# Performance work log

Hardware: AMD Instinct MI355X
Metric: run time of the kernel (lower is better)

The kernel has to match this reference:

```python
"""Hybrid bidirectional encoder trunk (DEPTH layers) applied to two request groups with shared weights.

Inputs: x_prompt (BATCH, SEQ, D_MODEL), x_sample (DEC_BATCH, DEC_SEQ, D_MODEL), then the weights.
Outputs: (y_prompt (BATCH, SEQ, D_MODEL), y_sample (DEC_BATCH, DEC_SEQ, D_MODEL)).

Per layer (sandwich RMSNorm around every sub-layer):
  x += 1/2 * post(SwiGLU_1(pre(x)))
  x += post(Mixer(pre(x)))   Mixer = parallel {bidirectional RG-LRU, bidirectional S5, dilated window attention}
  x += 1/2 * post(SwiGLU_2(pre(x)))
"""
import math
import numpy as np
import jax
import jax.numpy as jnp
from jax import lax

D_MODEL = 2048
BATCH = 4
SEQ = 2048
DEPTH = 2
DEC_BATCH = 1
DEC_SEQ = 16384

LRU_WIDTH = D_MODEL // 2
LRU_BLOCKS = 16
LRU_BLOCK_W = LRU_WIDTH // LRU_BLOCKS
LRU_CONV_W = 4
LRU_C = 8.0
S5_WIDTH = D_MODEL // 2
S5_GROUP_CH = 16
S5_GROUPS = S5_WIDTH // S5_GROUP_CH
S5_STATE = 64
HEAD_DIM = 64
ATT_GROUPS = ((128, 1), (512, 4), (2048, 16))
N_ATT_GROUPS = 3
ATT_WIDTH = 3 * D_MODEL // 4
ATT_HEADS = ATT_WIDTH // HEAD_DIM
HEADS_PER_GROUP = ATT_HEADS // N_ATT_GROUPS
ATT_OUT = HEADS_PER_GROUP * HEAD_DIM
Q_BLOCK = 128
REL_BUCKETS = 32
REL_MAX_DIST = 1024
D_FF = 11 * D_MODEL // 4
N_NORMS = 6
N_IN = 2 * LRU_WIDTH + S5_WIDTH + 3 * ATT_WIDTH + 3 * D_MODEL
RMS_EPS = 1e-6
NEG_INF = -1e30


def _t5_buckets(rel):
    half = REL_BUCKETS // 2
    max_exact = half // 2
    sign = (rel > 0).astype(np.int32) * half
    n = np.abs(rel)
    large = max_exact + (np.log(np.maximum(n, 1) / max_exact)
                         / np.log(REL_MAX_DIST / max_exact) * (half - max_exact)).astype(np.int32)
    large = np.minimum(large, half - 1)
    return sign + np.where(n < max_exact, n, large)


def _rmsnorm(x, g):
    x32 = x.astype(jnp.float32)
    y = x32 * lax.rsqrt(jnp.mean(x32 * x32, axis=-1, keepdims=True) + RMS_EPS)
    return (y * g.astype(jnp.float32)).astype(x.dtype)


def _swiglu(h, w1, w3, w2):
    return (jax.nn.silu(h @ w1) * (h @ w3)) @ w2


def _centred_dwconv(x, w, b):
    T = x.shape[1]
    left = LRU_CONV_W // 2
    xp = jnp.pad(x, ((0, 0), (left, LRU_CONV_W - 1 - left), (0, 0)))
    y = b
    for kk in range(LRU_CONV_W):
        y = y + xp[:, kk:kk + T] * w[kk]
    return y


def _linear_combine(e1, e2):
    a1, b1 = e1
    a2, b2 = e2
    return a1 * a2, a2 * b1 + b2


def _complex_combine(e1, e2):
    ar1, ai1, br1, bi1 = e1
    ar2, ai2, br2, bi2 = e2
    return (ar2 * ar1 - ai2 * ai1, ar2 * ai1 + ai2 * ar1,
            ar2 * br1 - ai2 * bi1 + br2, ar2 * bi1 + ai2 * br1 + bi2)


def _rglru_direction(xc, wa, ba, wx, bx, lam, reverse):
    B, T, W = xc.shape
    xb = xc.reshape(B, T, LRU_BLOCKS, LRU_BLOCK_W)
    r = jax.nn.sigmoid(jnp.einsum('btni,nij->btnj', xb, wa).reshape(B, T, W) + ba)
    i = jax.nn.sigmoid(jnp.einsum('btni,nij->btnj', xb, wx).reshape(B, T, W) + bx)
    log_a = -LRU_C * r * jax.nn.softplus(-lam.astype(jnp.float32))
    a = jnp.exp(log_a)
    b = jnp.sqrt(-jnp.expm1(2.0 * log_a)) * (i * xc)
    _, h = lax.associative_scan(_linear_combine, (a, b), axis=1, reverse=reverse)
    return h


def _s5_direction(u, lam_re, lam_im, log_dt, b_re, b_im, c_re, c_im, reverse):
    B, T, _ = u.shape
    lr = lam_re.astype(jnp.float32)
    li = lam_im.astype(jnp.float32)
    dt = jnp.exp(log_dt.astype(jnp.float32))[:, None]
    mag = jnp.exp(lr * dt)
    ar = mag * jnp.cos(li * dt)
    ai = mag * jnp.sin(li * dt)
    den = lr * lr + li * li
    cr = ((ar - 1.0) * lr + ai * li) / den
    ci = (ai * lr - (ar - 1.0) * li) / den
    bbr = cr[..., None] * b_re - ci[..., None] * b_im
    bbi = cr[..., None] * b_im + ci[..., None] * b_re
    ug = u.reshape(B, T, S5_GROUPS, S5_GROUP_CH)
    bur = jnp.einsum('btgc,gpc->btgp', ug, bbr)
    bui = jnp.einsum('btgc,gpc->btgp', ug, bbi)
    arb = jnp.broadcast_to(ar, bur.shape)
    aib = jnp.broadcast_to(ai, bur.shape)
    _, _, xr, xi = lax.associative_scan(_complex_combine, (arb, aib, bur, bui), axis=1, reverse=reverse)
    y = jnp.einsum('btgp,gcp->btgc', xr, c_re) - jnp.einsum('btgp,gcp->btgc', xi, c_im)
    return y.reshape(B, T, S5_WIDTH)


def _dilated_attention(q, k, v, rel_bias):
    B, T, H, Dh = q.shape
    n_blk = T // Q_BLOCK
    q = q * (HEAD_DIM ** -0.5)
    specs = []
    for g, (window, dil) in enumerate(ATT_GROUPS):
        n_side = (window // 2) // dil
        offs = dil * np.arange(-n_side, n_side + 1)
        hs = slice(g * HEADS_PER_GROUP, (g + 1) * HEADS_PER_GROUP)
        bias = rel_bias[_t5_buckets(offs)][:, hs].T.astype(jnp.float32)
        specs.append((offs, bias, q[:, :, hs], k[:, :, hs], v[:, :, hs]))

    def block(i):
        pos = i * Q_BLOCK + jnp.arange(Q_BLOCK)
        outs, lses = [], []
        for offs, bias, qg, kg, vg in specs:
            idx = pos[:, None] + offs[None, :]
            valid = (idx >= 0) & (idx < T)
            idx = jnp.clip(idx, 0, T - 1)
            qb = lax.dynamic_slice_in_dim(qg, i * Q_BLOCK, Q_BLOCK, axis=1)
            kb = jnp.take(kg, idx, axis=1)
            vb = jnp.take(vg, idx, axis=1)
            s = jnp.einsum('bqhd,bqjhd->bhqj', qb, kb).astype(jnp.float32) + bias[None, :, None, :]
            s = jnp.where(valid[None, None], s, NEG_INF)
            lse = jax.nn.logsumexp(s, axis=-1)
            p = jnp.exp(s - lse[..., None])
            outs.append(jnp.einsum('bhqj,bqjhd->bqhd', p, vb.astype(jnp.float32)))
            lses.append(lse)
        wts = jnp.transpose(jax.nn.softmax(jnp.stack(lses, axis=-1), axis=-1), (0, 2, 1, 3))
        o = jnp.sum(jnp.stack(outs, axis=-1) * wts[..., None, :], axis=-1)
        return o.reshape(B, Q_BLOCK, ATT_OUT).astype(q.dtype)

    y = lax.map(block, jnp.arange(n_blk))
    return jnp.transpose(y, (1, 0, 2, 3)).reshape(B, T, ATT_OUT)


def _mixer(h, w_in, conv_w, conv_b, lru_wa, lru_ba, lru_wx, lru_bx, lru_L,
           lam_re, lam_im, log_dt, b_re, b_im, c_re, c_im, s5_d, glu_w, glu_b,
           w_br_lru, w_br_s5, w_br_att, w_out, rel_bias):
    B, T, _ = h.shape
    z = h @ w_in
    cuts = np.cumsum([LRU_WIDTH, LRU_WIDTH, S5_WIDTH, ATT_WIDTH, ATT_WIDTH, ATT_WIDTH, D_MODEL, D_MODEL])
    xl, gl, u, q, k, v, ga, gb, gc = jnp.split(z, [int(c) for c in cuts], axis=-1)
    xc = _centred_dwconv(xl, conv_w, conv_b).astype(jnp.float32)
    y_lru = (_rglru_direction(xc, lru_wa[0], lru_ba[0], lru_wx[0], lru_bx[0], lru_L[0], False)
             + _rglru_direction(xc, lru_wa[1], lru_ba[1], lru_wx[1], lru_bx[1], lru_L[1], True))
    y_lru = y_lru.astype(h.dtype) * jax.nn.gelu(gl)
    u32 = u.astype(jnp.float32)
    y = (_s5_direction(u32, lam_re[0], lam_im[0], log_dt[0], b_re[0], b_im[0], c_re[0], c_im[0], False)
         + _s5_direction(u32, lam_re[1], lam_im[1], log_dt[1], b_re[1], b_im[1], c_re[1], c_im[1], True)
         + s5_d * u32)
    y1 = jax.nn.gelu(y)
    y_s5 = (y1 * jax.nn.sigmoid(y1 @ glu_w + glu_b)).astype(h.dtype)
    y_att = _dilated_attention(q.reshape(B, T, ATT_HEADS, HEAD_DIM), k.reshape(B, T, ATT_HEADS, HEAD_DIM),
                               v.reshape(B, T, ATT_HEADS, HEAD_DIM), rel_bias)
    m = (jax.nn.sigmoid(ga) * (y_lru @ w_br_lru)
         + jax.nn.sigmoid(gb) * (y_s5 @ w_br_s5)
         + jax.nn.sigmoid(gc) * (y_att @ w_br_att))
    return m @ w_out


def _trunk(x, params):
    (norm_g, w_in, lru_conv_w, lru_conv_b, lru_wa, lru_ba, lru_wx, lru_bx, lru_L,
     s5_lam_re, s5_lam_im, s5_log_dt, s5_b_re, s5_b_im, s5_c_re, s5_c_im, s5_d, s5_glu_w, s5_glu_b,
     rel_bias, w_br_lru, w_br_s5, w_br_att, w_out, ffn_w1, ffn_w3, ffn_w2) = params
    for l in range(DEPTH):
        g = norm_g[l]
        h = _rmsnorm(x, g[0])
        x = x + 0.5 * _rmsnorm(_swiglu(h, ffn_w1[l, 0], ffn_w3[l, 0], ffn_w2[l, 0]), g[1])
        h = _rmsnorm(x, g[2])
        mix = _mixer(h, w_in[l], lru_conv_w[l], lru_conv_b[l], lru_wa[l], lru_ba[l], lru_wx[l], lru_bx[l], lru_L[l],
                     s5_lam_re[l], s5_lam_im[l], s5_log_dt[l], s5_b_re[l], s5_b_im[l], s5_c_re[l], s5_c_im[l],
                     s5_d[l], s5_glu_w[l], s5_glu_b[l], w_br_lru[l], w_br_s5[l], w_br_att[l], w_out[l], rel_bias)
        x = x + _rmsnorm(mix, g[3])
        h = _rmsnorm(x, g[4])
        x = x + 0.5 * _rmsnorm(_swiglu(h, ffn_w1[l, 1], ffn_w3[l, 1], ffn_w2[l, 1]), g[5])
    return x


def setup_inputs(seed: int = 0) -> dict:
    key = jax.random.key(seed)
    ks = jax.random.split(key, 32)
    f32 = jnp.float32
    L, D = DEPTH, D_MODEL

    def nrm(k, shape, scale):
        return jax.random.normal(k, shape, f32) * scale

    x_prompt = nrm(ks[0], (BATCH, SEQ, D), 1.0)
    x_sample = nrm(ks[1], (DEC_BATCH, DEC_SEQ, D), 1.0)
    norm_g = 1.0 + nrm(ks[2], (L, N_NORMS, D), 0.02)
    w_in = nrm(ks[3], (L, D, N_IN), D ** -0.5)
    lru_conv_w = nrm(ks[4], (L, LRU_CONV_W, LRU_WIDTH), LRU_CONV_W ** -0.5)
    lru_conv_b = nrm(ks[5], (L, LRU_WIDTH), 0.01)
    lru_wa = nrm(ks[6], (L, 2, LRU_BLOCKS, LRU_BLOCK_W, LRU_BLOCK_W), LRU_BLOCK_W ** -0.5)
    lru_ba = nrm(ks[7], (L, 2, LRU_WIDTH), 0.01)
    lru_wx = nrm(ks[8], (L, 2, LRU_BLOCKS, LRU_BLOCK_W, LRU_BLOCK_W), LRU_BLOCK_W ** -0.5)
    lru_bx = nrm(ks[9], (L, 2, LRU_WIDTH), 0.01)
    a_init = jax.random.uniform(ks[10], (L, 2, LRU_WIDTH), f32, 0.9, 0.999) ** (1.0 / LRU_C)
    lru_L = jnp.log(a_init) - jnp.log1p(-a_init)
    n_idx = jnp.arange(S5_STATE, dtype=f32)
    s5_lam_re = -0.5 + nrm(ks[11], (L, 2, S5_GROUPS, S5_STATE), 0.02)
    s5_lam_im = jnp.pi * n_idx + nrm(ks[12], (L, 2, S5_GROUPS, S5_STATE), 0.02)
    s5_log_dt = jax.random.uniform(ks[13], (L, 2, S5_GROUPS), f32, math.log(1e-3), math.log(1e-1))
    s5_b_re = nrm(ks[14], (L, 2, S5_GROUPS, S5_STATE, S5_GROUP_CH), (2 * S5_GROUP_CH) ** -0.5)
    s5_b_im = nrm(ks[15], (L, 2, S5_GROUPS, S5_STATE, S5_GROUP_CH), (2 * S5_GROUP_CH) ** -0.5)
    s5_c_re = nrm(ks[16], (L, 2, S5_GROUPS, S5_GROUP_CH, S5_STATE), 0.5)
    s5_c_im = nrm(ks[17], (L, 2, S5_GROUPS, S5_GROUP_CH, S5_STATE), 0.5)
    s5_d = nrm(ks[18], (L, S5_WIDTH), 1.0)
    s5_glu_w = nrm(ks[19], (L, S5_WIDTH, S5_WIDTH), S5_WIDTH ** -0.5)
    s5_glu_b = nrm(ks[20], (L, S5_WIDTH), 0.01)
    rel_bias = nrm(ks[21], (REL_BUCKETS, ATT_HEADS), 0.5)
    w_br_lru = nrm(ks[22], (L, LRU_WIDTH, D), LRU_WIDTH ** -0.5)
    w_br_s5 = nrm(ks[23], (L, S5_WIDTH, D), S5_WIDTH ** -0.5)
    w_br_att = nrm(ks[24], (L, ATT_OUT, D), ATT_OUT ** -0.5)
    w_out = nrm(ks[25], (L, D, D), D ** -0.5)
    ffn_w1 = nrm(ks[26], (L, 2, D, D_FF), D ** -0.5)
    ffn_w3 = nrm(ks[27], (L, 2, D, D_FF), D ** -0.5)
    ffn_w2 = nrm(ks[28], (L, 2, D_FF, D), D_FF ** -0.5)
    return {'x_prompt': x_prompt, 'x_sample': x_sample, 'norm_g': norm_g, 'w_in': w_in,
            'lru_conv_w': lru_conv_w, 'lru_conv_b': lru_conv_b, 'lru_wa': lru_wa, 'lru_ba': lru_ba,
            'lru_wx': lru_wx, 'lru_bx': lru_bx, 'lru_L': lru_L,
            's5_lam_re': s5_lam_re, 's5_lam_im': s5_lam_im, 's5_log_dt': s5_log_dt,
            's5_b_re': s5_b_re, 's5_b_im': s5_b_im, 's5_c_re': s5_c_re, 's5_c_im': s5_c_im,
            's5_d': s5_d, 's5_glu_w': s5_glu_w, 's5_glu_b': s5_glu_b, 'rel_bias': rel_bias,
            'w_br_lru': w_br_lru, 'w_br_s5': w_br_s5, 'w_br_att': w_br_att, 'w_out': w_out,
            'ffn_w1': ffn_w1, 'ffn_w3': ffn_w3, 'ffn_w2': ffn_w2}


def reference(x_prompt, x_sample, norm_g, w_in, lru_conv_w, lru_conv_b, lru_wa, lru_ba, lru_wx, lru_bx, lru_L,
              s5_lam_re, s5_lam_im, s5_log_dt, s5_b_re, s5_b_im, s5_c_re, s5_c_im, s5_d, s5_glu_w, s5_glu_b,
              rel_bias, w_br_lru, w_br_s5, w_br_att, w_out, ffn_w1, ffn_w3, ffn_w2):
    params = (norm_g, w_in, lru_conv_w, lru_conv_b, lru_wa, lru_ba, lru_wx, lru_bx, lru_L,
              s5_lam_re, s5_lam_im, s5_log_dt, s5_b_re, s5_b_im, s5_c_re, s5_c_im, s5_d, s5_glu_w, s5_glu_b,
              rel_bias, w_br_lru, w_br_s5, w_br_att, w_out, ffn_w1, ffn_w3, ffn_w2)
    y_prompt = _trunk(x_prompt, params)
    y_sample = _trunk(x_sample, params)
    return (y_prompt, y_sample)
```

## Files before the change

kernel.hip:

```cpp
#include <hip/hip_runtime.h>
#include <hip/hip_cooperative_groups.h>
#include <cstdio>
namespace cg = cooperative_groups;

#ifndef PROBE2
#define PROBE2 0
#endif
#define PREP(bit) for (int _r = 0; _r < (((PROBE2 >> (bit)) & 1) ? 2 : 1); ++_r)
#ifndef ONE_LAUNCH
#define ONE_LAUNCH 1
#endif

#define LAS __attribute__((address_space(3)))
typedef unsigned short bf16_t;
typedef short bf16x8 __attribute__((ext_vector_type(8)));
typedef float f32x4 __attribute__((ext_vector_type(4)));
typedef unsigned u32x4 __attribute__((ext_vector_type(4)));
typedef unsigned u32x2 __attribute__((ext_vector_type(2)));

constexpr int DM = 2048, MT = 24576, DFF = 5632, NSUB = MT / 16, NCHK = MT / 64;
constexpr float RMS_EPS = 1e-6f;
constexpr int LDS_BYTES = 147456;
constexpr int LDX = 2048 + 64;

constexpr size_t MiB = (size_t)1 << 20;
constexpr size_t SM_G = 0, SM_Y = 8 * MiB, SM_APOW = 24 * MiB, SM_BBAR = 26 * MiB, SM_KD = 27 * MiB, SM_LWT = 29 * MiB,
                 SM_SA = 30 * MiB, SM_SH = 33 * MiB, SM_CIN = 36 * MiB, SM_LSE = 39 * MiB, SM_RS = 41 * MiB + 512 * 1024, SM_BAR = 41 * MiB + 768 * 1024;
constexpr size_t WS_W = 42 * MiB, WS_H = 122 * MiB, WS_BIG = 222 * MiB, WS_END = 918 * MiB;
constexpr size_t B_XL = WS_BIG, B_GL = WS_BIG + 48 * MiB, B_A2 = WS_BIG + 96 * MiB, B_Q = WS_BIG + 192 * MiB, B_K = WS_BIG + 264 * MiB,
                 B_V = WS_BIG + 336 * MiB, B_GA = WS_BIG + 408 * MiB, B_GB = WS_BIG + 504 * MiB, B_GC = WS_BIG + 600 * MiB;
constexpr size_t B_HID = WS_BIG, B_Y = B_GA, B_Y1 = B_K, B_YATT = B_K + 48 * MiB, B_M = B_A2;
constexpr size_t O_S = 0, O_YS5 = 96 * MiB;
constexpr size_t W_13 = 0, W_2 = (size_t)11264 * LDX;
constexpr size_t W_IN = 0, W_GLU = (size_t)13824 * LDX, W_BRL = W_GLU + 1048576, W_BRS = W_BRL + 2097152, W_BRA = W_BRS + 2097152, W_OUT = W_BRA + 1048576;

struct Params { const float* in[29]; float* out; unsigned char* ws; int ph_lo, ph_hi; };

__device__ const unsigned char BUCKET[3][132] = {
 {11,11,11,11,11,11,11,11,11,11,11,11,11,11,11,10,10,10,10,10,10,10,10,10,10,10,10,10,10,10,10,10,10,10,10,10,10,10,9,9,9,9,9,9,9,9,9,9,9,9,8,8,8,8,8,8,8,7,6,5,4,3,2,1,0,17,18,19,20,21,22,23,24,24,24,24,24,24,24,25,25,25,25,25,25,25,25,25,25,25,25,26,26,26,26,26,26,26,26,26,26,26,26,26,26,26,26,26,26,26,26,26,26,26,27,27,27,27,27,27,27,27,27,27,27,27,27,27,27,0,0,0},
 {13,13,13,13,13,13,13,13,13,13,13,13,13,13,13,13,13,13,13,13,13,13,13,12,12,12,12,12,12,12,12,12,12,12,12,12,12,12,12,12,12,12,11,11,11,11,11,11,11,11,11,11,10,10,10,10,10,10,9,9,9,8,8,4,0,20,24,24,25,25,25,26,26,26,26,26,26,27,27,27,27,27,27,27,27,27,27,28,28,28,28,28,28,28,28,28,28,28,28,28,28,28,28,28,28,28,29,29,29,29,29,29,29,29,29,29,29,29,29,29,29,29,29,29,29,29,29,29,29,0,0,0},
 {15,15,15,15,15,15,15,15,15,15,15,15,15,15,15,15,15,15,15,15,15,15,15,15,15,15,15,15,15,15,14,14,14,14,14,14,14,14,14,14,14,14,14,14,14,13,13,13,13,13,13,13,13,13,12,12,12,12,12,11,11,10,10,9,0,25,26,26,27,27,28,28,28,28,28,29,29,29,29,29,29,29,29,29,30,30,30,30,30,30,30,30,30,30,30,30,30,30,30,31,31,31,31,31,31,31,31,31,31,31,31,31,31,31,31,31,31,31,31,31,31,31,31,31,31,31,31,31,31,0,0,0}};

__device__ __forceinline__ unsigned cvt_pk_bf16(float lo, float hi) { unsigned r; asm("v_cvt_pk_bf16_f32 %0, %1, %2" : "=v"(r) : "v"(lo), "v"(hi)); return r; }
__device__ __forceinline__ bf16_t f2bf(float f) { return (bf16_t)(cvt_pk_bf16(f, 0.f) & 0xffffu); }
__device__ __forceinline__ float bf2f(bf16_t b) { return __uint_as_float(((unsigned)b) << 16); }
__device__ __forceinline__ float bflo(unsigned w) { return __uint_as_float(w << 16); }
__device__ __forceinline__ float bfhi(unsigned w) { return __uint_as_float(w & 0xffff0000u); }
__device__ __forceinline__ float sigm(float x) { return __builtin_amdgcn_rcpf(1.0f + __expf(-x)); }
__device__ __forceinline__ float silu(float x) { return x * sigm(x); }
__device__ __forceinline__ float gelu_t(float x) { return x * sigm(1.5957691216057308f * (x + 0.044715f * x * x * x)); }
__device__ __forceinline__ float wave_sum(float v) {
#pragma unroll
    for (int o = 32; o >= 1; o >>= 1) v += __shfl_xor(v, o);
    return v;
}

__device__ __forceinline__ int ltid() { int t = threadIdx.x; asm volatile("" : "+v"(t)); return t; }
__device__ __forceinline__ int lbid() { int b = blockIdx.x; asm volatile("" : "+s"(b)); return b; }

typedef float f32x2 __attribute__((ext_vector_type(2)));
__device__ __forceinline__ f32x2 exp2_2(f32x2 v) { f32x2 r; r.x = __builtin_amdgcn_exp2f(v.x); r.y = __builtin_amdgcn_exp2f(v.y); return r; }
__device__ __forceinline__ f32x2 rcp_2(f32x2 v) { f32x2 r; r.x = __builtin_amdgcn_rcpf(v.x); r.y = __builtin_amdgcn_rcpf(v.y); return r; }
__device__ __forceinline__ f32x2 swiglu2(f32x2 a, f32x2 b, float rn, float r2) { const f32x2 q = rcp_2(exp2_2(a * rn) + 1.0f); return (a * b) * (q * r2); }
__device__ __forceinline__ f32x2 gelu2(f32x2 v) { const f32x2 z = v * ((v * v) * (-0.10294324f) + (-2.3022082f)); return v * rcp_2(exp2_2(z) + 1.0f); }
__device__ __forceinline__ f32x2 sigm2(f32x2 a, float rn) { return rcp_2(exp2_2(a * rn) + 1.0f); }

constexpr int BM = 256, BK = 64, HALF = 128, HTB = HALF * BK * 2, NXCD = 8, WGM = 8;
__device__ __forceinline__ int lds_byte(int r, int c) { const int st = (r >> 4) * 2 + (c >> 5), rr = r & 15, cc = c & 31, ob = rr * 64 + cc * 2; return st * 1024 + (ob ^ (((ob >> 9) & 1) << 5)); }
__device__ __forceinline__ void stage_rc(int b, int& R, int& C) { const int st = b / 1024, sb = b % 1024, swz = sb ^ (((sb >> 9) & 1) << 5); R = (st >> 1) * 16 + swz / 64; C = (st & 1) * 32 + (swz % 64) / 2; }
__device__ __forceinline__ int perm32(int rho) { const int n = rho >> 4, i = rho & 15; return 8 * (i >> 2) + 4 * n + (i & 3); }

struct Unit { int pm, pn, b; };
struct Gemm { const bf16_t* A; const bf16_t* Bt; int lda, ldb, K, nM, nN, nb; size_t sA, sB; };
struct Order {
    int nM, nN, nwg, tot, G, c, nb;
    __device__ void init(const Gemm& g, int G_, int c_) { nM = g.nM; nN = g.nN; nwg = nM * nN; nb = g.nb; tot = nwg * nb; G = G_; c = c_; }
    __device__ bool next(int i, Unit& u) const {
        const long L = (long)i * G + c; if (L >= tot) return false;
        if (nb > 1) { const int b = (int)(L / nwg), rem = (int)(L % nwg); u.b = b; u.pm = rem % nM; u.pn = rem / nM; return true; }
        int wgid = (int)L; { const int q = nwg / NXCD, r = nwg % NXCD, xcd = wgid % NXCD, off = wgid / NXCD; wgid = (xcd < r ? xcd * (q + 1) : r * (q + 1) + (xcd - r) * q) + off; }
        const int nig = WGM * nN, gid = wgid / nig, fm = gid * WGM, gsz = (nM - fm) < WGM ? (nM - fm) : WGM;
        u.pm = fm + ((wgid % nig) % gsz); u.pn = (wgid % nig) / gsz; u.b = 0; return true;
    }
};

template <class Epi>
__device__ __forceinline__ void gemm_phase(LAS unsigned char* lds, const Gemm g, const Epi& E) {
    Order S; S.init(g, (int)gridDim.x, lbid());
    const int tid = ltid(), wid = __builtin_amdgcn_readfirstlane(tid >> 6), lane = tid & 63, wr = wid >> 2, wc = wid & 3, fr = lane & 15, fq = lane >> 4;
    const int K = g.K, nt = K / BK;
    unsigned voffA[2], voffB[2];
#pragma unroll
    for (int i = 0; i < 2; ++i) { int R, C; stage_rc(tid * 16 + i * 8192, R, C); const int Rb = Epi::PERM ? ((R & ~31) + perm32(R & 31)) : R;
        voffA[i] = (unsigned)(R * g.lda + C) * 2u; voffB[i] = (unsigned)(Rb * g.ldb + C) * 2u; }
    const size_t kstep = (size_t)(BK * 2);
    const size_t hstepA = (size_t)HALF * g.lda * 2, hstepB = (size_t)HALF * g.ldb * 2;
    const size_t tstepA = 2 * hstepA, tstepB = 2 * hstepB;
    const unsigned ldsw = (unsigned)wid * 1024u;
    const int aoff = lds_byte(wr * 64 + fr, fq * 8), boff = lds_byte(wc * 32 + fr, fq * 8);
#define PG8_SA(b, h) (((b) * 2 + (h)) * HTB)
#define PG8_SB(b, h) ((4 + (b) * 2 + (h)) * HTB)
#define PG8_STAGE(bufoff, gbase, voff) do { _Pragma("unroll") for (int _i = 0; _i < 2; ++_i) \
        __builtin_amdgcn_global_load_lds((const unsigned*)((const char*)(gbase) + (voff)[_i]), (LAS unsigned*)(lds + (bufoff) + ldsw + _i * 8192), 16, 0, 0); } while (0)
#define PG8_LDA(dst, b, h) do { _Pragma("unroll") for (int m = 0; m < 4; ++m) _Pragma("unroll") for (int k = 0; k < 2; ++k) dst[m][k] = *(const LAS bf16x8*)(lds + PG8_SA(b, h) + aoff + m * 2048 + k * 1024); } while (0)
#define PG8_LDB(dst, b, h) do { _Pragma("unroll") for (int n = 0; n < 2; ++n) _Pragma("unroll") for (int k = 0; k < 2; ++k) dst[n][k] = *(const LAS bf16x8*)(lds + PG8_SB(b, h) + boff + n * 2048 + k * 1024); } while (0)
#define PG8_MMA(ai, bj, At, Bt) do { __builtin_amdgcn_s_setprio(1); _Pragma("unroll") for (int m = 0; m < 4; ++m) _Pragma("unroll") for (int n = 0; n < 2; ++n) _Pragma("unroll") for (int k = 0; k < 2; ++k) \
        acc[ai][bj][m][n] = __builtin_amdgcn_mfma_f32_16x16x32_bf16(Bt[n][k], At[m][k], acc[ai][bj][m][n], 0, 0, 0); __builtin_amdgcn_s_setprio(0); } while (0)
#define PG8_WAIT_V(n) asm volatile("s_waitcnt vmcnt(" #n ")" ::: "memory")
#define PG8_WAIT_L(n) asm volatile("s_waitcnt lgkmcnt(" #n ")" ::: "memory")
#define PG8_BAR __builtin_amdgcn_s_barrier()
#define PG8_SCHED __builtin_amdgcn_sched_barrier(0)
    Unit cur, nxt; int ui = 0;
    if (!S.next(0, cur)) return;
    f32x4 acc[2][2][4][2];
#pragma unroll
    for (int a = 0; a < 2; ++a)
#pragma unroll
        for (int b = 0; b < 2; ++b)
#pragma unroll
            for (int m = 0; m < 4; ++m)
#pragma unroll
                for (int n = 0; n < 2; ++n) acc[a][b][m][n] = (f32x4){0.f, 0.f, 0.f, 0.f};
    bf16x8 At[4][2], B0[2][2], B1[2][2];
    const char* cA = (const char*)(g.A + (size_t)cur.b * g.sA) + (size_t)cur.pm * tstepA; const char* cB = (const char*)(g.Bt + (size_t)cur.b * g.sB) + (size_t)cur.pn * tstepB;
    PG8_STAGE(PG8_SB(0, 0), cB, voffB); PG8_STAGE(PG8_SA(0, 0), cA, voffA); PG8_STAGE(PG8_SB(0, 1), cB + hstepB, voffB); PG8_STAGE(PG8_SA(0, 1), cA + hstepA, voffA);
    if (wr == 1) PG8_BAR;
    PG8_WAIT_V(4); PG8_BAR;
    PG8_STAGE(PG8_SB(1, 0), cB + kstep, voffB); PG8_STAGE(PG8_SA(1, 0), cA + kstep, voffA); PG8_STAGE(PG8_SB(1, 1), cB + hstepB + kstep, voffB);
    PG8_WAIT_V(6); PG8_BAR;
    for (;;) {
        const bool has_next = S.next(ui + 1, nxt);
        const char* nA = has_next ? (const char*)(g.A + (size_t)nxt.b * g.sA) + (size_t)nxt.pm * tstepA : cA; const char* nB = has_next ? (const char*)(g.Bt + (size_t)nxt.b * g.sB) + (size_t)nxt.pn * tstepB : cB;
        for (int t = 0; t < nt; t += 2) {
            const bool last = (t == nt - 2);
            const char* a1 = cA + (size_t)(t + 1) * kstep;
            const char* a2 = last ? nA : cA + (size_t)(t + 2) * kstep; const char* b2 = last ? nB : cB + (size_t)(t + 2) * kstep;
            const char* a3 = a2 + kstep; const char* b3 = b2 + kstep;
            PG8_LDB(B0, 0, 0); PG8_SCHED; PG8_LDA(At, 0, 0); PG8_STAGE(PG8_SA(1, 1), a1 + hstepA, voffA);
            PG8_WAIT_L(8); PG8_BAR; PG8_WAIT_L(0); PG8_MMA(0, 0, At, B0); PG8_BAR; PG8_SCHED;
            PG8_LDB(B1, 0, 1); PG8_STAGE(PG8_SB(0, 0), b2, voffB);
            PG8_BAR; PG8_WAIT_L(0); PG8_MMA(0, 1, At, B1); PG8_BAR;
            PG8_LDA(At, 0, 1); PG8_STAGE(PG8_SA(0, 0), a2, voffA);
            PG8_BAR; PG8_WAIT_L(0); PG8_MMA(1, 0, At, B0); PG8_BAR; PG8_SCHED;
            PG8_STAGE(PG8_SB(0, 1), b2 + hstepB, voffB);
            PG8_WAIT_V(6); PG8_BAR; PG8_MMA(1, 1, At, B1); PG8_BAR;
            PG8_LDB(B0, 1, 0); PG8_SCHED; PG8_LDA(At, 1, 0); PG8_STAGE(PG8_SA(0, 1), a2 + hstepA, voffA);
            PG8_WAIT_L(8); PG8_BAR; PG8_WAIT_L(0); PG8_MMA(0, 0, At, B0); PG8_BAR; PG8_SCHED;
            PG8_LDB(B1, 1, 1); PG8_STAGE(PG8_SB(1, 0), b3, voffB);
            PG8_BAR; PG8_WAIT_L(0); PG8_MMA(0, 1, At, B1); PG8_BAR;
            PG8_LDA(At, 1, 1); PG8_STAGE(PG8_SA(1, 0), a3, voffA);
            PG8_BAR; PG8_WAIT_L(0); PG8_MMA(1, 0, At, B0); PG8_BAR; PG8_SCHED;
            PG8_STAGE(PG8_SB(1, 1), b3 + hstepB, voffB);
            PG8_WAIT_V(6); PG8_BAR; PG8_MMA(1, 1, At, B1); PG8_BAR;
        }
        E(acc, cur, wr, wc, fr, fq);
        if (!has_next) break;
#pragma unroll
        for (int a = 0; a < 2; ++a)
#pragma unroll
            for (int b = 0; b < 2; ++b)
#pragma unroll
                for (int m = 0; m < 4; ++m)
#pragma unroll
                    for (int n = 0; n < 2; ++n) acc[a][b][m][n] = (f32x4){0.f, 0.f, 0.f, 0.f};
        cur = nxt; cA = nA; cB = nB; ++ui;
    }
    PG8_WAIT_V(0);
    if (wr == 0) PG8_BAR;
    PG8_BAR;
#undef PG8_SA
#undef PG8_SB
#undef PG8_STAGE
#undef PG8_LDA
#undef PG8_LDB
#undef PG8_MMA
#undef PG8_WAIT_V
#undef PG8_WAIT_L
#undef PG8_BAR
#undef PG8_SCHED
}

typedef const f32x4 (&AccRef)[2][2][4][2];
__device__ __forceinline__ u32x4 pack8(f32x4 v0, f32x4 v1) { u32x4 w; w.x = cvt_pk_bf16(v0[0], v0[1]); w.y = cvt_pk_bf16(v0[2], v0[3]); w.z = cvt_pk_bf16(v1[0], v1[1]); w.w = cvt_pk_bf16(v1[2], v1[3]); return w; }
__device__ __forceinline__ void unpack8(u32x4 w, f32x4& v0, f32x4& v1) { v0 = (f32x4){bflo(w.x), bfhi(w.x), bflo(w.y), bfhi(w.y)}; v1 = (f32x4){bflo(w.z), bfhi(w.z), bflo(w.w), bfhi(w.w)}; }

struct EpiSwiglu {
    static constexpr bool PERM = true; bf16_t* O; const float* rs;
    __device__ __forceinline__ void operator()(AccRef acc, const Unit& u, int wr, int wc, int fr, int fq) const {
        const int row0 = u.pm * BM + wr * 64 + fr, col = u.pn * 128 + wc * 32 + 8 * fq;
#pragma unroll
        for (int ai = 0; ai < 2; ++ai)
#pragma unroll
            for (int m = 0; m < 4; ++m) {
                f32x4 v0, v1; const float r = rs[row0 + ai * HALF + m * 16], rn = r * -1.4426950408889634f, r2 = r * r;
                { const f32x4 a0 = acc[ai][0][m][0], a1 = acc[ai][0][m][1], b0 = acc[ai][1][m][0], b1 = acc[ai][1][m][1];
                  const f32x2 o0 = swiglu2((f32x2){a0[0], a0[1]}, (f32x2){b0[0], b0[1]}, rn, r2), o1 = swiglu2((f32x2){a0[2], a0[3]}, (f32x2){b0[2], b0[3]}, rn, r2);
                  const f32x2 o2 = swiglu2((f32x2){a1[0], a1[1]}, (f32x2){b1[0], b1[1]}, rn, r2), o3 = swiglu2((f32x2){a1[2], a1[3]}, (f32x2){b1[2], b1[3]}, rn, r2);
                  v0 = (f32x4){o0.x, o0.y, o1.x, o1.y}; v1 = (f32x4){o2.x, o2.y, o3.x, o3.y}; }
                *(u32x4*)(O + (size_t)(row0 + ai * HALF + m * 16) * DFF + col) = pack8(v0, v1);
            }
    }
};
struct EpiBf16 {
    static constexpr bool PERM = true; bf16_t* O; int ldc;
    __device__ __forceinline__ void operator()(AccRef acc, const Unit& u, int wr, int wc, int fr, int fq) const {
        const int row0 = u.pm * BM + wr * 64 + fr, col0 = u.pn * BM + wc * 32 + 8 * fq;
#pragma unroll
        for (int ai = 0; ai < 2; ++ai)
#pragma unroll
            for (int m = 0; m < 4; ++m)
#pragma unroll
                for (int bj = 0; bj < 2; ++bj)
                    *(u32x4*)(O + (size_t)(row0 + ai * HALF + m * 16) * ldc + col0 + bj * HALF) = pack8(acc[ai][bj][m][0], acc[ai][bj][m][1]);
    }
};
struct EpiWin {
    static constexpr bool PERM = true; unsigned char* ws; const float* rs;
    __device__ __forceinline__ void operator()(AccRef acc, const Unit& u, int wr, int wc, int fr, int fq) const {
        const int pn = u.pn; int act, ld, cb; size_t base;
        if (pn < 4) { act = 0; ld = 1024; cb = pn * 256; base = B_XL; }
        else if (pn < 8) { act = 1; ld = 1024; cb = (pn - 4) * 256; base = B_GL; }
        else if (pn < 12) { act = 2; ld = 0; cb = (pn - 8) * 256; base = B_A2; }
        else if (pn < 18) { act = 3; ld = 1536; cb = (pn - 12) * 256; base = B_Q; }
        else if (pn < 24) { act = 0; ld = 1536; cb = (pn - 18) * 256; base = B_K; }
        else if (pn < 30) { act = 0; ld = 1536; cb = (pn - 24) * 256; base = B_V; }
        else if (pn < 38) { act = 4; ld = 2048; cb = (pn - 30) * 256; base = B_GA; }
        else if (pn < 46) { act = 4; ld = 2048; cb = (pn - 38) * 256; base = B_GB; }
        else { act = 4; ld = 2048; cb = (pn - 46) * 256; base = B_GC; }
        bf16_t* O = (bf16_t*)(ws + base);
        const int row0 = u.pm * BM + wr * 64 + fr, col0 = cb + wc * 32 + 8 * fq;
#pragma unroll
        for (int ai = 0; ai < 2; ++ai)
#pragma unroll
            for (int m = 0; m < 4; ++m)
#pragma unroll
                for (int bj = 0; bj < 2; ++bj) {
                    const int row = row0 + ai * HALF + m * 16, col = col0 + bj * HALF;
                    const float r = rs[row]; f32x4 v0 = acc[ai][bj][m][0], v1 = acc[ai][bj][m][1];
                    if (act == 1) { v0 *= r; v1 *= r;
                        const f32x2 o0 = gelu2((f32x2){v0[0], v0[1]}), o1 = gelu2((f32x2){v0[2], v0[3]}), o2 = gelu2((f32x2){v1[0], v1[1]}), o3 = gelu2((f32x2){v1[2], v1[3]});
                        v0 = (f32x4){o0.x, o0.y, o1.x, o1.y}; v1 = (f32x4){o2.x, o2.y, o3.x, o3.y}; }
                    else if (act == 4) { const float rn = r * -1.4426950408889634f;
                        const f32x2 o0 = sigm2((f32x2){v0[0], v0[1]}, rn), o1 = sigm2((f32x2){v0[2], v0[3]}, rn), o2 = sigm2((f32x2){v1[0], v1[1]}, rn), o3 = sigm2((f32x2){v1[2], v1[3]}, rn);
                        v0 = (f32x4){o0.x, o0.y, o1.x, o1.y}; v1 = (f32x4){o2.x, o2.y, o3.x, o3.y}; }
                    else { const float rr = act == 3 ? r * 0.125f : r; v0 *= rr; v1 *= rr; }
                    size_t off;
                    if (act == 2) off = ((size_t)(col >> 4) * NSUB + (row >> 4)) * 512 + (row & 15) * 16 + (col & 15);
                    else off = (size_t)row * ld + col;
                    *(u32x4*)(O + off) = pack8(v0, v1);
                }
    }
};
struct EpiS {
    static constexpr bool PERM = false; float* S;
    __device__ __forceinline__ void operator()(AccRef acc, const Unit& u, int wr, int wc, int fr, int fq) const {
        const int row0 = u.pm * BM + wr * 64 + fr, col0 = wc * 32 + 4 * fq;
        float* base = S + (size_t)u.b * NSUB * 256;
#pragma unroll
        for (int ai = 0; ai < 2; ++ai)
#pragma unroll
            for (int m = 0; m < 4; ++m)
#pragma unroll
                for (int bj = 0; bj < 2; ++bj)
#pragma unroll
                    for (int n = 0; n < 2; ++n)
                        *(f32x4*)(base + (size_t)(row0 + ai * HALF + m * 16) * 256 + col0 + bj * HALF + n * 16) = acc[ai][bj][m][n];
    }
};
struct EpiY {
    static constexpr bool PERM = true; bf16_t* Y1;
    __device__ __forceinline__ void operator()(AccRef acc, const Unit& u, int wr, int wc, int fr, int fq) const {
        const int row0 = u.pm * BM + wr * 64 + fr, n0 = wc * 32 + 8 * fq;
#pragma unroll
        for (int ai = 0; ai < 2; ++ai)
#pragma unroll
            for (int m = 0; m < 4; ++m)
#pragma unroll
                for (int bj = 0; bj < 2; ++bj) {
                    const int j = row0 + ai * HALF + m * 16, nn = n0 + bj * HALF, tok = j * 16 + (nn >> 4);
                    f32x4 v0 = acc[ai][bj][m][0], v1 = acc[ai][bj][m][1];
#pragma unroll
                    for (int q = 0; q < 4; ++q) { v0[q] = gelu_t(v0[q]); v1[q] = gelu_t(v1[q]); }
                    *(u32x4*)(Y1 + (size_t)tok * 1024 + u.b * 16 + (nn & 15)) = pack8(v0, v1);
                }
    }
};
struct EpiGlu {
    static constexpr bool PERM = true; const bf16_t* Y1; bf16_t* O; const float* bias;
    __device__ __forceinline__ void operator()(AccRef acc, const Unit& u, int wr, int wc, int fr, int fq) const {
        const int row0 = u.pm * BM + wr * 64 + fr, col0 = u.pn * BM + wc * 32 + 8 * fq;
#pragma unroll
        for (int bj = 0; bj < 2; ++bj) {
            const int col = col0 + bj * HALF;
            const f32x4 b0 = *(const f32x4*)(bias + col), b1 = *(const f32x4*)(bias + col + 4);
#pragma unroll
            for (int ai = 0; ai < 2; ++ai)
#pragma unroll
                for (int m = 0; m < 4; ++m) {
                    const size_t off = (size_t)(row0 + ai * HALF + m * 16) * 1024 + col;
                    f32x4 y0, y1v; unpack8(*(const u32x4*)(Y1 + off), y0, y1v);
                    f32x4 v0 = acc[ai][bj][m][0] + b0, v1 = acc[ai][bj][m][1] + b1;
#pragma unroll
                    for (int q = 0; q < 4; ++q) { v0[q] = y0[q] * sigm(v0[q]); v1[q] = y1v[q] * sigm(v1[q]); }
                    *(u32x4*)(O + off) = pack8(v0, v1);
                }
        }
    }
};
template <bool FIRST> struct EpiMerge {
    static constexpr bool PERM = true; const bf16_t* Gt; bf16_t* Mo;
    __device__ __forceinline__ void operator()(AccRef acc, const Unit& u, int wr, int wc, int fr, int fq) const {
        const int row0 = u.pm * BM + wr * 64 + fr, col0 = u.pn * BM + wc * 32 + 8 * fq;
#pragma unroll
        for (int ai = 0; ai < 2; ++ai)
#pragma unroll
            for (int m = 0; m < 4; ++m)
#pragma unroll
                for (int bj = 0; bj < 2; ++bj) {
                    const size_t off = (size_t)(row0 + ai * HALF + m * 16) * 2048 + col0 + bj * HALF;
                    f32x4 g0, g1; unpack8(*(const u32x4*)(Gt + off), g0, g1);
                    f32x4 v0 = g0 * acc[ai][bj][m][0], v1 = g1 * acc[ai][bj][m][1];
                    if (!FIRST) { f32x4 p0, p1; unpack8(*(const u32x4*)(Mo + off), p0, p1); v0 += p0; v1 += p1; }
                    *(u32x4*)(Mo + off) = pack8(v0, v1);
                }
    }
};

__device__ void cvt_job(unsigned char* shm, const float* src, bf16_t* dst, int K, int N, int mode, const float* kscale = nullptr, int ldd = 0) {
    if (ldd == 0) ldd = K;
    bf16_t* T = (bf16_t*)shm;
    const int tid = ltid(), bid = lbid(), nkt = K / 64, nnt = N / 256, tot = nkt * nnt;
    for (int t = bid; t < tot; t += gridDim.x) {
        const int nti = t % nnt, kt = t / nnt;
        { const int k = tid >> 3, n8 = (tid & 7) * 8;
          const float* s = src + (size_t)(kt * 64 + k) * N + nti * 256 + n8; const float ks = kscale ? kscale[kt * 64 + k] : 1.0f;
          f32x4 v[8];
#pragma unroll
          for (int q = 0; q < 4; ++q) { v[2 * q] = *(const f32x4*)(s + q * 64); v[2 * q + 1] = *(const f32x4*)(s + q * 64 + 4); }
#pragma unroll
          for (int q = 0; q < 4; ++q)
#pragma unroll
              for (int j = 0; j < 4; ++j) { T[(q * 64 + n8 + j) * 72 + k] = f2bf(v[2 * q][j] * ks); T[(q * 64 + n8 + 4 + j) * 72 + k] = f2bf(v[2 * q + 1][j] * ks); } }
        __syncthreads();
#pragma unroll
        for (int q = 0; q < 4; ++q) { const int n = q * 64 + (tid >> 3), k8 = (tid & 7) * 8; const int nn = nti * 256 + n;
          const int drow = mode == 0 ? nn : ((nn >> 7) * 256 + (nn & 127) + (mode == 2 ? 128 : 0));
          *(u32x4*)(dst + (size_t)drow * ldd + kt * 64 + k8) = *(const u32x4*)(T + n * 72 + k8); }
        __syncthreads();
    }
}
__device__ void cvt_ffn(const Params& p, unsigned char* shm, int l, int sub) {
    bf16_t* W = (bf16_t*)(p.ws + WS_W); const size_t wo = (size_t)(l * 2 + sub) * DM * DFF;
    const float* gk = p.in[2] + (l * 6 + (sub ? 4 : 0)) * DM;
    cvt_job(shm, p.in[26] + wo, W + W_13, DM, DFF, 1, gk, LDX);
    cvt_job(shm, p.in[27] + wo, W + W_13, DM, DFF, 2, gk, LDX);
    cvt_job(shm, p.in[28] + wo, W + W_2, DFF, DM, 0);
}
__device__ void cvt_mixer(const Params& p, unsigned char* shm, int l) {
    bf16_t* W = (bf16_t*)(p.ws + WS_W);
    cvt_job(shm, p.in[3] + (size_t)l * DM * 13824, W + W_IN, DM, 13824, 0, p.in[2] + (l * 6 + 2) * DM, LDX);
    cvt_job(shm, p.in[19] + (size_t)l * 1024 * 1024, W + W_GLU, 1024, 1024, 0);
    cvt_job(shm, p.in[22] + (size_t)l * 1024 * DM, W + W_BRL, 1024, DM, 0);
    cvt_job(shm, p.in[23] + (size_t)l * 1024 * DM, W + W_BRS, 1024, DM, 0);
    cvt_job(shm, p.in[24] + (size_t)l * 512 * DM, W + W_BRA, 512, DM, 0);
    cvt_job(shm, p.in[25] + (size_t)l * DM * DM, W + W_OUT, DM, DM, 0);
}

__device__ void norm_rows(const Params& p, int mode, float scale, const float* gpost) {
    const int tid = ltid(), bid = lbid(), lane = tid & 63, wid = tid >> 6;
    bf16_t* X = (bf16_t*)(p.ws + WS_H); const bf16_t* Y = (const bf16_t*)(p.ws + B_Y); float* RS = (float*)(p.ws + SM_RS);
    for (int row = bid * 8 + wid; row < MT; row += gridDim.x * 8) {
        f32x4 xv[8];
        if (mode == 0) {
            const float* xr = row < 8192 ? p.in[0] + (size_t)row * DM : p.in[1] + (size_t)(row - 8192) * DM;
#pragma unroll
            for (int c = 0; c < 4; ++c) { xv[2 * c] = *(const f32x4*)(xr + (c * 64 + lane) * 8); xv[2 * c + 1] = *(const f32x4*)(xr + (c * 64 + lane) * 8 + 4); }
        } else {
            f32x4 yv[8]; float ss = 0.f;
#pragma unroll
            for (int c = 0; c < 4; ++c) { unpack8(*(const u32x4*)(X + (size_t)row * LDX + (c * 64 + lane) * 8), xv[2 * c], xv[2 * c + 1]); unpack8(*(const u32x4*)(Y + (size_t)row * DM + (c * 64 + lane) * 8), yv[2 * c], yv[2 * c + 1]); }
#pragma unroll
            for (int c = 0; c < 8; ++c) ss += yv[c][0] * yv[c][0] + yv[c][1] * yv[c][1] + yv[c][2] * yv[c][2] + yv[c][3] * yv[c][3];
            ss = wave_sum(ss);
            const float rs = rsqrtf(ss * (1.0f / DM) + RMS_EPS) * scale;
#pragma unroll
            for (int c = 0; c < 4; ++c) { const f32x4 g0 = *(const f32x4*)(gpost + (c * 64 + lane) * 8), g1 = *(const f32x4*)(gpost + (c * 64 + lane) * 8 + 4);
                xv[2 * c] += yv[2 * c] * g0 * rs; xv[2 * c + 1] += yv[2 * c + 1] * g1 * rs; }
        }
        if (mode == 2) {
#pragma unroll
            for (int c = 0; c < 4; ++c) { *(f32x4*)(p.out + (size_t)row * DM + (c * 64 + lane) * 8) = xv[2 * c]; *(f32x4*)(p.out + (size_t)row * DM + (c * 64 + lane) * 8 + 4) = xv[2 * c + 1]; }
        } else {
            float ss = 0.f;
#pragma unroll
            for (int c = 0; c < 8; ++c) ss += xv[c][0] * xv[c][0] + xv[c][1] * xv[c][1] + xv[c][2] * xv[c][2] + xv[c][3] * xv[c][3];
            ss = wave_sum(ss);
#pragma unroll
            for (int c = 0; c < 4; ++c) *(u32x4*)(X + (size_t)row * LDX + (c * 64 + lane) * 8) = pack8(xv[2 * c], xv[2 * c + 1]);
            if (lane == 0) RS[row] = rsqrtf(ss * (1.0f / DM) + RMS_EPS);
        }
    }
}

__device__ void s5_stage1(const Params& p, int l) {
    float2* Apow = (float2*)(p.ws + SM_APOW); float2* Bbar = (float2*)(p.ws + SM_BBAR);
    for (int idx = lbid() * 512 + ltid(); idx < 8192; idx += gridDim.x * 512) {
        const float lr = p.in[11][l * 8192 + idx], li = p.in[12][l * 8192 + idx], dt = expf(p.in[13][l * 128 + (idx >> 6)]);
        float ar = 1.f, ai = 0.f;
        for (int k = 0; k < 18; ++k) { const float mag = expf((float)k * lr * dt); float s, c; sincosf((float)k * li * dt, &s, &c); Apow[idx * 18 + k] = make_float2(mag * c, mag * s); if (k == 1) { ar = mag * c; ai = mag * s; } }
        const float den = lr * lr + li * li, cr = ((ar - 1.0f) * lr + ai * li) / den, ci = (ai * lr - (ar - 1.0f) * li) / den;
        for (int c = 0; c < 16; ++c) { const float br = p.in[14][(size_t)l * 131072 + idx * 16 + c], bi = p.in[15][(size_t)l * 131072 + idx * 16 + c];
            Bbar[idx * 16 + c] = make_float2(cr * br - ci * bi, cr * bi + ci * br); }
    }
}
__device__ void s5_stage2(const Params& p, int l) {
    const float2* Apow = (const float2*)(p.ws + SM_APOW); const float2* Bbar = (const float2*)(p.ws + SM_BBAR);
    float* Kd = (float*)(p.ws + SM_KD); bf16_t* Gm = (bf16_t*)(p.ws + SM_G); bf16_t* Ym = (bf16_t*)(p.ws + SM_Y); bf16_t* LWT = (bf16_t*)(p.ws + SM_LWT);
    const float* cre = p.in[16] + (size_t)l * 131072; const float* cim = p.in[17] + (size_t)l * 131072;
    const int gs = gridDim.x * 512, t0 = lbid() * 512 + ltid();
    for (int o = t0; o < 524288; o += gs) {
        const int c2 = o & 15, c = (o >> 4) & 15, k = (o >> 8) & 15, dg = o >> 12;
        float acc = 0.f;
        for (int pp = 0; pp < 64; ++pp) { const int sidx = dg * 64 + pp; const float2 A = Apow[sidx * 18 + k], Bb = Bbar[sidx * 16 + c2];
            const float Cr = cre[(dg * 16 + c) * 64 + pp], Ci = cim[(dg * 16 + c) * 64 + pp];
            const float abr = A.x * Bb.x - A.y * Bb.y, abi = A.x * Bb.y + A.y * Bb.x; acc += Cr * abr - Ci * abi; }
        Kd[o] = acc;
    }
    for (int o = t0; o < 64 * 65536; o += gs) {
        const int kk = o & 255, n = (o >> 8) & 255, g = o >> 16;
        { const int d = n >> 7, ri = (n >> 6) & 1, pp = n & 63, s = kk >> 4, c2 = kk & 15, e = d == 0 ? 15 - s : s; const int sidx = (d * 64 + g) * 64 + pp;
          const float2 A = Apow[sidx * 18 + e], Bb = Bbar[sidx * 16 + c2];
          Gm[o] = f2bf(ri ? A.x * Bb.y + A.y * Bb.x : A.x * Bb.x - A.y * Bb.y); }
        { const int tau = n >> 4, c = n & 15, d = kk >> 7, ri = (kk >> 6) & 1, pp = kk & 63, e = d == 0 ? tau + 1 : 16 - tau; const int sidx = (d * 64 + g) * 64 + pp;
          const float2 A = Apow[sidx * 18 + e]; const float Cr = cre[((d * 64 + g) * 16 + c) * 64 + pp], Ci = cim[((d * 64 + g) * 16 + c) * 64 + pp];
          Ym[((size_t)g * 256 + n) * 512 + 256 + kk] = f2bf(ri ? -(Cr * A.y + Ci * A.x) : Cr * A.x - Ci * A.y); }
    }
    for (int o = t0; o < 262144; o += gs) {
        const int i = o & 63, j = (o >> 6) & 63, n = (o >> 12) & 15, gate = (o >> 16) & 1, d = o >> 17;
        const float* src = gate ? p.in[8] : p.in[6];
        LWT[o] = f2bf(src[(size_t)((l * 2 + d) * 16 + n) * 4096 + i * 64 + j]);
    }
}
__device__ void s5_stage3(const Params& p, int l) {
    const float* Kd = (const float*)(p.ws + SM_KD); bf16_t* Ym = (bf16_t*)(p.ws + SM_Y); const float* Dk = p.in[18] + l * 1024;
    for (int o = lbid() * 512 + ltid(); o < 64 * 65536; o += gridDim.x * 512) {
        const int kk = o & 255, n = (o >> 8) & 255, g = o >> 16, s = kk >> 4, c2 = kk & 15, tau = n >> 4, c = n & 15;
        float v = 0.f;
        if (s <= tau) v += Kd[((0 * 64 + g) * 16 + (tau - s)) * 256 + c * 16 + c2];
        if (s >= tau) v += Kd[((1 * 64 + g) * 16 + (s - tau)) * 256 + c * 16 + c2];
        if (s == tau && c == c2) v += Dk[g * 16 + c];
        Ym[((size_t)g * 256 + n) * 512 + kk] = f2bf(v);
    }
}
__device__ void s5_bscan(const Params& p, unsigned char* shm) {
    const float2* Apow = (const float2*)(p.ws + SM_APOW); const float* S = (const float*)((const unsigned char*)p.out + O_S); bf16_t* A2 = (bf16_t*)(p.ws + B_A2);
    float2* Es = (float2*)shm;
    const int tid = ltid();
    for (int it = lbid(); it < 192; it += gridDim.x) {
        const bool lng = it < 128;
        const int pp = tid & 63, g = lng ? it >> 1 : it - 128, d = lng ? (it & 1) : ((tid >> 6) & 1), seg = lng ? tid >> 6 : 0, seq = lng ? 4 : tid >> 7;
        const int j0 = lng ? 512 + seg * 128 : seq * 128;
        const float2 A16 = Apow[((d * 64 + g) * 64 + pp) * 18 + 16];
        const float* Sg = S + (size_t)g * NSUB * 256 + d * 128 + pp; bf16_t* Xg = A2 + (size_t)g * NSUB * 512 + 256 + d * 128 + pp;
        float xr = 0.f, xi = 0.f;
        if (lng) {
            for (int jb = 0; jb < 128; jb += 16) {
                float sr[16], si[16];
#pragma unroll
                for (int u = 0; u < 16; ++u) { const int j = d ? (j0 + 127 - (jb + u)) : (j0 + jb + u); sr[u] = Sg[(size_t)j * 256]; si[u] = Sg[(size_t)j * 256 + 64]; }
#pragma unroll
                for (int u = 0; u < 16; ++u) { const float nr = A16.x * xr - A16.y * xi + sr[u], ni = A16.x * xi + A16.y * xr + si[u]; xr = nr; xi = ni; }
            }
            Es[seg * 64 + pp] = make_float2(xr, xi);
            float2 Ab = A16;
#pragma unroll
            for (int q = 0; q < 7; ++q) Ab = make_float2(Ab.x * Ab.x - Ab.y * Ab.y, 2.0f * Ab.x * Ab.y);
            __syncthreads();
            xr = 0.f; xi = 0.f;
            for (int q = 0; q < 8; ++q) { const int sq = d ? 7 - q : q; const bool use = d ? (sq > seg) : (sq < seg);
                if (use) { const float2 E = Es[sq * 64 + pp]; const float nr = Ab.x * xr - Ab.y * xi + E.x, ni = Ab.x * xi + Ab.y * xr + E.y; xr = nr; xi = ni; } }
        }
        for (int jb = 0; jb < 128; jb += 16) {
            float sr[16], si[16];
#pragma unroll
            for (int u = 0; u < 16; ++u) { const int j = d ? (j0 + 127 - (jb + u)) : (j0 + jb + u); sr[u] = Sg[(size_t)j * 256]; si[u] = Sg[(size_t)j * 256 + 64]; }
#pragma unroll
            for (int u = 0; u < 16; ++u) { const int j = d ? (j0 + 127 - (jb + u)) : (j0 + jb + u);
                Xg[(size_t)j * 512] = f2bf(xr); Xg[(size_t)j * 512 + 64] = f2bf(xi);
                const float nr = A16.x * xr - A16.y * xi + sr[u], ni = A16.x * xi + A16.y * xr + si[u]; xr = nr; xi = ni; }
        }
        __syncthreads();
    }
}

template <int PASS>
__device__ void lru_items(const Params& p, unsigned char* shm, int l) {
    bf16_t* xraw = (bf16_t*)shm;
    float* xcf = (float*)(shm + 8704);
    bf16_t* xcb = (bf16_t*)(shm + 25344);
    bf16_t* wt = (bf16_t*)(shm + 34560);
    float* As = (float*)(shm + 71424);
    float* Bs = (float*)(shm + 104192);
    float* Pq = (float*)(shm + 136960);
    float* Hq = (float*)(shm + 139008);
    const bf16_t* XL = (const bf16_t*)(p.ws + B_XL); bf16_t* GL = (bf16_t*)(p.ws + B_GL); const bf16_t* LWT = (const bf16_t*)(p.ws + SM_LWT);
    float* SA = (float*)(p.ws + SM_SA); float* SH = (float*)(p.ws + SM_SH); const float* CIN = (const float*)(p.ws + SM_CIN);
    const float* cw = p.in[4] + l * 4096; const float* cbias = p.in[5] + l * 1024;
    const int tid = ltid(), lane = tid & 63, w = tid >> 6, fr = lane & 15, fq = lane >> 4, G_ = gridDim.x, total = NCHK * 16;
    int n_loaded = -1;
    float c0 = 0.f, c1 = 0.f, c2 = 0.f, c3 = 0.f, cb = 0.f, gba[4], gbx[4], gsp[4];
#pragma unroll
    for (int jt = 0; jt < 4; ++jt) { gba[jt] = 0.f; gbx[jt] = 0.f; gsp[jt] = 0.f; }
    u32x4 xr0 = (u32x4){0u, 0u, 0u, 0u}, xr1 = (u32x4){0u, 0u, 0u, 0u};
#define LRU_LOAD(IT) do { const int ck_ = (IT) >> 4, n_ = (IT) & 15, t0_ = ck_ * 64; const int ss_ = t0_ < 8192 ? (t0_ & ~2047) : 8192, se_ = t0_ < 8192 ? ss_ + 2048 : MT; \
        { const int row = tid >> 3, c8 = tid & 7, tok = t0_ - 2 + row; xr0 = (u32x4){0u, 0u, 0u, 0u}; if (tok >= ss_ && tok < se_) xr0 = *(const u32x4*)(XL + (size_t)tok * 1024 + n_ * 64 + c8 * 8); } \
        if (tid < 24) { const int row = 64 + (tid >> 3), c8 = tid & 7, tok = t0_ - 2 + row; xr1 = (u32x4){0u, 0u, 0u, 0u}; if (tok >= ss_ && tok < se_) xr1 = *(const u32x4*)(XL + (size_t)tok * 1024 + n_ * 64 + c8 * 8); } } while (0)
    int it = lbid();
    if (it < total) LRU_LOAD(it);
    for (; it < total; it += G_) {
        const int ck = it >> 4, n = it & 15, t0 = ck * 64;
        *(u32x4*)(xraw + (tid >> 3) * 64 + (tid & 7) * 8) = xr0;
        if (tid < 24) *(u32x4*)(xraw + (64 + (tid >> 3)) * 64 + (tid & 7) * 8) = xr1;
        if (n != n_loaded) {
            n_loaded = n;
#pragma unroll
            for (int i = 0; i < 4; ++i) { const int e = tid + 512 * i, mtx = e >> 9, rem = e & 511, j = rem >> 3, c8 = rem & 7;
                *(u32x4*)(wt + (mtx * 64 + j) * 72 + c8 * 8) = *(const u32x4*)(LWT + ((size_t)(mtx * 16 + n) * 64 + j) * 64 + c8 * 8); }
            { const int ch = n * 64 + (tid & 63); c0 = cw[ch]; c1 = cw[1024 + ch]; c2 = cw[2048 + ch]; c3 = cw[3072 + ch]; cb = cbias[ch]; }
#pragma unroll
            for (int jt = 0; jt < 4; ++jt) { const int pi = (l * 2 + (w >> 2)) * 1024 + n * 64 + jt * 16 + fr; gba[jt] = p.in[7][pi]; gbx[jt] = p.in[9][pi]; gsp[jt] = -8.0f * log1pf(__expf(-p.in[10][pi])); }
        }
        u32x4 glv = (u32x4){0u, 0u, 0u, 0u}; float cin = 0.f;
        const size_t go = (size_t)(t0 + (tid >> 3)) * 1024 + n * 64 + (tid & 7) * 8;
        const size_t so = (size_t)(ck * 2 + ((tid >> 6) & 1)) * 1024 + n * 64 + (tid & 63);
        if (PASS == 1) { glv = *(const u32x4*)(GL + go); cin = CIN[so]; }
        __syncthreads();
        if (it + G_ < total) LRU_LOAD(it + G_);
        { const int j = tid & 63;
#pragma unroll
          for (int i = 0; i < 8; ++i) { const int t = (tid >> 6) + 8 * i;
              const float v = cb + bf2f(xraw[t * 64 + j]) * c0 + bf2f(xraw[(t + 1) * 64 + j]) * c1 + bf2f(xraw[(t + 2) * 64 + j]) * c2 + bf2f(xraw[(t + 3) * 64 + j]) * c3;
              xcf[t * 65 + j] = v; xcb[t * 72 + j] = f2bf(v); } }
        __syncthreads();
        { const int d = w >> 2, tt = w & 3;
          const bf16x8 a0 = *(const bf16x8*)(xcb + (tt * 16 + fr) * 72 + fq * 8), a1 = *(const bf16x8*)(xcb + (tt * 16 + fr) * 72 + 32 + fq * 8);
#pragma unroll
          for (int jt = 0; jt < 4; ++jt) {
              f32x4 accr = (f32x4){0.f, 0.f, 0.f, 0.f}, acci = (f32x4){0.f, 0.f, 0.f, 0.f};
              const bf16_t* wr_ = wt + ((d * 2 + 0) * 64 + jt * 16 + fr) * 72 + fq * 8; const bf16_t* wi_ = wt + ((d * 2 + 1) * 64 + jt * 16 + fr) * 72 + fq * 8;
              accr = __builtin_amdgcn_mfma_f32_16x16x32_bf16(a0, *(const bf16x8*)wr_, accr, 0, 0, 0);
              accr = __builtin_amdgcn_mfma_f32_16x16x32_bf16(a1, *(const bf16x8*)(wr_ + 32), accr, 0, 0, 0);
              acci = __builtin_amdgcn_mfma_f32_16x16x32_bf16(a0, *(const bf16x8*)wi_, acci, 0, 0, 0);
              acci = __builtin_amdgcn_mfma_f32_16x16x32_bf16(a1, *(const bf16x8*)(wi_ + 32), acci, 0, 0, 0);
              const int j = jt * 16 + fr;
#pragma unroll
              for (int i = 0; i < 4; ++i) { const int t = tt * 16 + fq * 4 + i;
                  const float r = sigm(accr[i] + gba[jt]), ig = sigm(acci[i] + gbx[jt]), a = __expf(r * gsp[jt]);
                  As[(d * 64 + t) * 64 + j] = a;
                  Bs[(d * 64 + t) * 64 + j] = sqrtf(fmaxf(1.0f - a * a, 0.f)) * ig * xcf[t * 65 + j]; }
          } }
        __syncthreads();
        {
            const int seg = tid >> 7, d = (tid >> 6) & 1, j = tid & 63;
            float h = 0.f, P = 1.f;
#pragma unroll
            for (int s = 0; s < 16; ++s) { const int st = seg * 16 + s, t = d ? 63 - st : st; const float a = As[(d * 64 + t) * 64 + j]; h = a * h + Bs[(d * 64 + t) * 64 + j]; P *= a; }
            Pq[seg * 128 + (tid & 127)] = P; Hq[seg * 128 + (tid & 127)] = h;
            __syncthreads();
            if (PASS == 0) {
                if (tid < 128) { float hh = Hq[tid], PP = Pq[tid];
#pragma unroll
                    for (int q = 1; q < 4; ++q) { const float pq = Pq[q * 128 + tid]; hh = pq * hh + Hq[q * 128 + tid]; PP *= pq; }
                    SA[so] = PP; SH[so] = hh; }
            } else {
                float c = cin;
#pragma unroll
                for (int q = 0; q < 3; ++q) if (q < seg) c = Pq[q * 128 + (tid & 127)] * c + Hq[q * 128 + (tid & 127)];
#pragma unroll
                for (int s = 0; s < 16; ++s) { const int st = seg * 16 + s, t = d ? 63 - st : st; c = As[(d * 64 + t) * 64 + j] * c + Bs[(d * 64 + t) * 64 + j]; Bs[(d * 64 + t) * 64 + j] = c; }
                __syncthreads();
                const int t = tid >> 3, c8 = tid & 7;
                f32x4 g0, g1; unpack8(glv, g0, g1);
                const f32x4 f0 = *(const f32x4*)(Bs + t * 64 + c8 * 8), f1 = *(const f32x4*)(Bs + t * 64 + c8 * 8 + 4), r0 = *(const f32x4*)(Bs + (64 + t) * 64 + c8 * 8), r1 = *(const f32x4*)(Bs + (64 + t) * 64 + c8 * 8 + 4);
                *(u32x4*)(GL + go) = pack8((f0 + r0) * g0, (f1 + r1) * g1);
            }
        }
        __syncthreads();
    }
#undef LRU_LOAD
}
__device__ void lru_carry(const Params& p) {
    const float* SA = (const float*)(p.ws + SM_SA); const float* SH = (const float*)(p.ws + SM_SH); float* CIN = (float*)(p.ws + SM_CIN);
    const int tid_ = ltid();
    for (int it = lbid(); it < 20; it += gridDim.x) {
        const int c = it * 512 + tid_, ch = c & 1023, d = (c >> 10) & 1, seq = c >> 11;
        const int k0 = seq < 4 ? seq * 32 : 128, nk = seq < 4 ? 32 : 256;
        float carry = 0.f;
        for (int kb = 0; kb < nk; kb += 8) {
            float a[8], h[8];
#pragma unroll
            for (int u = 0; u < 8; ++u) { const int k = d ? (k0 + nk - 1 - (kb + u)) : (k0 + kb + u); a[u] = SA[(size_t)(k * 2 + d) * 1024 + ch]; h[u] = SH[(size_t)(k * 2 + d) * 1024 + ch]; }
#pragma unroll
            for (int u = 0; u < 8; ++u) { const int k = d ? (k0 + nk - 1 - (kb + u)) : (k0 + kb + u); CIN[(size_t)(k * 2 + d) * 1024 + ch] = carry; carry = a[u] * carry + h[u]; }
        }
    }
}

struct AttnGeom { int hd, seq_start, dil, n_lat, r, q0; };
__device__ __forceinline__ AttnGeom attn_geom(int it) {
    AttnGeom G; G.hd = it / 192; const int qt = it % 192;
    int T, lt; if (qt < 64) { G.seq_start = (qt >> 4) * 2048; T = 2048; lt = qt & 15; } else { G.seq_start = 8192; T = 16384; lt = qt - 64; }
    const int g = G.hd >> 3; G.dil = g == 0 ? 1 : (g == 1 ? 4 : 16); G.n_lat = T / G.dil; const int tpr = G.n_lat >> 7; G.r = lt / tpr; G.q0 = (lt % tpr) << 7; return G;
}
__device__ void attn_items(const Params& p, unsigned char* shm) {
    bf16_t* Ks = (bf16_t*)shm;
    bf16_t* Vt = (bf16_t*)(shm + 36864);
    bf16_t* Ps = (bf16_t*)(shm + 77824);
    float* BT = (float*)(shm + 120832);
    bf16_t* Qb = (bf16_t*)(p.ws + B_Q); const bf16_t* Kb = (const bf16_t*)(p.ws + B_K); const bf16_t* Vb = (const bf16_t*)(p.ws + B_V);
    float* LSE = (float*)(p.ws + SM_LSE);
    const int tid = ltid(), lane = tid & 63, w = tid >> 6, fr = lane & 15, fq = lane >> 4, G_ = gridDim.x;
    for (int i = tid; i < 24 * 129; i += 512) { const int hd = i / 129, j = i % 129; BT[hd * 132 + j] = p.in[21][(int)BUCKET[hd >> 3][j] * 24 + hd]; }
    u32x4 kreg[5], vreg[5]; bf16x8 q0r, q1r;
    const int total = 24 * 192;
    int it = lbid();
#define ATT_LOAD(IT) do { const AttnGeom G = attn_geom(IT); \
        _Pragma("unroll") for (int i = 0; i < 5; ++i) { const int e = tid + 512 * i, kk = e >> 3, c8 = e & 7, lat = G.q0 - 64 + kk; const bool ok = e < 2176 && kk < 256 && lat >= 0 && lat < G.n_lat; \
            kreg[i] = (u32x4){0u, 0u, 0u, 0u}; vreg[i] = (u32x4){0u, 0u, 0u, 0u}; \
            if (ok) { const size_t go = (size_t)(G.seq_start + G.r + G.dil * lat) * 1536 + G.hd * 64 + c8 * 8; kreg[i] = *(const u32x4*)(Kb + go); vreg[i] = *(const u32x4*)(Vb + go); } } \
        const size_t qo = (size_t)(G.seq_start + G.r + G.dil * (G.q0 + 16 * w + fr)) * 1536 + G.hd * 64; \
        q0r = *(const bf16x8*)(Qb + qo + fq * 8); q1r = *(const bf16x8*)(Qb + qo + 32 + fq * 8); } while (0)
    if (it < total) ATT_LOAD(it);
    for (; it < total; it += G_) {
        const AttnGeom G = attn_geom(it);
#pragma unroll
        for (int i = 0; i < 5; ++i) { const int e = tid + 512 * i, kk = e >> 3, c8 = e & 7;
            if (e < 2176) {
                if (kk < 256) *(u32x4*)(Ks + kk * 72 + c8 * 8) = kreg[i];
#pragma unroll
                for (int j = 0; j < 8; ++j) Vt[(c8 * 8 + j) * 320 + (kk ^ (c8 << 3))] = (bf16_t)((vreg[i][j >> 1] >> ((j & 1) * 16)) & 0xffffu); } }
        const bf16x8 aq0 = q0r, aq1 = q1r;
        __syncthreads();
        if (it + G_ < total) ATT_LOAD(it + G_);
        const float* bs = BT + G.hd * 132;
        f32x4 s[9];
#pragma unroll
        for (int kt = 0; kt < 9; ++kt) { const bf16_t* kr = Ks + (16 * w + 16 * kt + fr) * 72 + fq * 8;
            f32x4 a = (f32x4){0.f, 0.f, 0.f, 0.f};
            a = __builtin_amdgcn_mfma_f32_16x16x32_bf16(aq0, *(const bf16x8*)kr, a, 0, 0, 0);
            a = __builtin_amdgcn_mfma_f32_16x16x32_bf16(aq1, *(const bf16x8*)(kr + 32), a, 0, 0, 0); s[kt] = a; }
        float mx[4], ls[4];
#pragma unroll
        for (int i = 0; i < 4; ++i) { const int qi = fq * 4 + i; float m = -3.0e38f;
#pragma unroll
            for (int kt = 0; kt < 9; ++kt) { const int rel = 16 * kt + fr - 64 - qi, klat = G.q0 - 64 + 16 * w + 16 * kt + fr;
                const bool ok = rel >= -64 && rel <= 64 && klat >= 0 && klat < G.n_lat; const int bi = min(max(rel + 64, 0), 128);
                const float v = ok ? s[kt][i] + bs[bi] : -1.0e30f; s[kt][i] = v; m = fmaxf(m, v); }
            m = fmaxf(m, __shfl_xor(m, 1)); m = fmaxf(m, __shfl_xor(m, 2)); m = fmaxf(m, __shfl_xor(m, 4)); m = fmaxf(m, __shfl_xor(m, 8));
            float sum = 0.f;
#pragma unroll
            for (int kt = 0; kt < 9; ++kt) { const float pv = __expf(s[kt][i] - m); s[kt][i] = pv; sum += pv; }
            sum += __shfl_xor(sum, 1); sum += __shfl_xor(sum, 2); sum += __shfl_xor(sum, 4); sum += __shfl_xor(sum, 8);
            mx[i] = m; ls[i] = sum; }
        bf16_t* Pw = Ps + w * 16 * 168;
#pragma unroll
        for (int i = 0; i < 4; ++i) {
#pragma unroll
            for (int kt = 0; kt < 9; ++kt) Pw[(fq * 4 + i) * 168 + 16 * kt + fr] = f2bf(s[kt][i]);
            Pw[(fq * 4 + i) * 168 + 144 + fr] = 0; }
        __syncthreads();
        f32x4 o[4];
#pragma unroll
        for (int nt = 0; nt < 4; ++nt) o[nt] = (f32x4){0.f, 0.f, 0.f, 0.f};
#pragma unroll
        for (int ks = 0; ks < 5; ++ks) { const bf16x8 ap = *(const bf16x8*)(Pw + fr * 168 + ks * 32 + fq * 8);
#pragma unroll
            for (int nt = 0; nt < 4; ++nt) { const int dim = nt * 16 + fr; o[nt] = __builtin_amdgcn_mfma_f32_16x16x32_bf16(ap, *(const bf16x8*)(Vt + dim * 320 + ((16 * w + ks * 32 + fq * 8) ^ ((dim >> 3) << 3))), o[nt], 0, 0, 0); } }
        __syncthreads();
#pragma unroll
        for (int i = 0; i < 4; ++i) { const float inv = 1.0f / ls[i];
#pragma unroll
            for (int nt = 0; nt < 4; ++nt) Pw[(fq * 4 + i) * 168 + nt * 16 + fr] = f2bf(o[nt][i] * inv);
            if (fr == 0) LSE[(size_t)(G.seq_start + G.r + G.dil * (G.q0 + 16 * w + fq * 4 + i)) * 24 + G.hd] = mx[i] + __logf(ls[i]); }
        __syncthreads();
#pragma unroll
        for (int h = 0; h < 2; ++h) { const int c = lane + 64 * h, row = c >> 3, c8 = c & 7;
            *(u32x4*)(Qb + (size_t)(G.seq_start + G.r + G.dil * (G.q0 + 16 * w + row)) * 1536 + G.hd * 64 + c8 * 8) = *(const u32x4*)(Pw + row * 168 + c8 * 8); }
        __syncthreads();
    }
#undef ATT_LOAD
}
__device__ void attn_combine(const Params& p) {
    const bf16_t* Ab = (const bf16_t*)(p.ws + B_Q); const float* LSE = (const float*)(p.ws + SM_LSE); bf16_t* YA = (bf16_t*)(p.ws + B_YATT);
    for (int e = lbid() * 512 + ltid(); e < MT * 64; e += gridDim.x * 512) {
        const int tok = e >> 6, h = (e >> 3) & 7, c8 = e & 7;
        const float l0 = LSE[(size_t)tok * 24 + h], l1 = LSE[(size_t)tok * 24 + 8 + h], l2 = LSE[(size_t)tok * 24 + 16 + h];
        const float m = fmaxf(l0, fmaxf(l1, l2)); float w0 = __expf(l0 - m), w1 = __expf(l1 - m), w2 = __expf(l2 - m); const float inv = 1.0f / (w0 + w1 + w2); w0 *= inv; w1 *= inv; w2 *= inv;
        f32x4 a0, a1, b0, b1, c0, c1;
        unpack8(*(const u32x4*)(Ab + (size_t)tok * 1536 + h * 64 + c8 * 8), a0, a1);
        unpack8(*(const u32x4*)(Ab + (size_t)tok * 1536 + (8 + h) * 64 + c8 * 8), b0, b1);
        unpack8(*(const u32x4*)(Ab + (size_t)tok * 1536 + (16 + h) * 64 + c8 * 8), c0, c1);
        *(u32x4*)(YA + (size_t)tok * 512 + h * 64 + c8 * 8) = pack8(a0 * w0 + b0 * w1 + c0 * w2, a1 * w0 + b1 * w1 + c1 * w2);
    }
}


#define XB_TMO      128
#define XB_XCNT(j)  (256  + 64 * (j))
#define XB_XSUB(j)  (1280 + 64 * (j))
#define XB_XGEN(j)  (2304 + 64 * (j))
#define XB_TOP      3328
#define XB_TOPGEN   3392
#define XCD_BAR_WORDS 3456
#define XB_SPIN_CAP (1u << 18)
__device__ __forceinline__ unsigned xb_ld(unsigned* p)              { return __hip_atomic_load(p, __ATOMIC_RELAXED, __HIP_MEMORY_SCOPE_AGENT); }
__device__ __forceinline__ unsigned xb_add(unsigned* p, unsigned v) { return __hip_atomic_fetch_add(p, v, __ATOMIC_RELAXED, __HIP_MEMORY_SCOPE_AGENT); }
__device__ __forceinline__ unsigned xb_xcc_id() { return (unsigned)__builtin_amdgcn_s_getreg((3 << 11) | 20) & 0xFu; }
#define XB_SPIN(cond, bar) do { unsigned _sp = 0; while (cond) { __builtin_amdgcn_s_sleep(1); \
    if ((++_sp & 255u) == 0u) { if (xb_ld(&(bar)[XB_TMO])) break; if (_sp > XB_SPIN_CAP) { atomicAdd(&(bar)[XB_TMO], 1u); break; } } } } while (0)
struct XcdBarrier { unsigned* bar; unsigned x; volatile LAS unsigned* st; };
__device__ __forceinline__ XcdBarrier xcd_barrier_post(unsigned* bar, volatile LAS unsigned* st) {
    XcdBarrier b; b.bar = bar; b.x = xb_xcc_id(); b.st = st;
    if (threadIdx.x == 0) (void)xb_add(&bar[XB_XCNT(b.x)], 1u);
    return b;
}
__device__ __forceinline__ void xcd_barrier_complete(unsigned* bar, unsigned x, unsigned& nloc, unsigned& nx) {
    const unsigned G = gridDim.x * gridDim.y * gridDim.z;
    unsigned sum, cnt, mine, sp = 0u;
    for (;;) {
        sum = 0u; cnt = 0u; mine = 0u;
#pragma unroll
        for (unsigned j = 0; j < 16; ++j) { const unsigned c = xb_ld(&bar[XB_XCNT(j)]); sum += c; cnt += (c > 0u) ? 1u : 0u; mine = (j == x) ? c : mine; }
        if (sum == G) break;
        __builtin_amdgcn_s_sleep(1);
        if ((++sp & 255u) == 0u) { if (xb_ld(&bar[XB_TMO])) break; if (sp > XB_SPIN_CAP) { atomicAdd(&bar[XB_TMO], 1u); break; } }
    }
    nloc = mine > 0u ? mine : 1u; nx = cnt > 0u ? cnt : 1u;
}
__device__ __forceinline__ void xcd_barrier(const XcdBarrier& b) {
    asm volatile("s_waitcnt vmcnt(0)" ::: "memory");
    __syncthreads();
    if (threadIdx.x == 0) {
        unsigned* bar = b.bar;
        __builtin_amdgcn_s_waitcnt(0);
        unsigned nloc = b.st[0], nx = b.st[1];
        if (nloc == 0u) { xcd_barrier_complete(bar, b.x, nloc, nx); b.st[0] = nloc; b.st[1] = nx; }
        const unsigned old = xb_add(&bar[XB_XSUB(b.x)], 1u);
        const unsigned gen = old / nloc;
        if (old + 1u == (gen + 1u) * nloc) {
            __builtin_amdgcn_fence(__ATOMIC_RELEASE, "agent");
            asm volatile("s_waitcnt vmcnt(0)" ::: "memory");
            const unsigned og = xb_add(&bar[XB_TOP], 1u);
            const unsigned tg = og / nx;
            if (og + 1u == (tg + 1u) * nx) xb_add(&bar[XB_TOPGEN], 1u);
            else XB_SPIN(xb_ld(&bar[XB_TOPGEN]) == tg, bar);
            __builtin_amdgcn_fence(__ATOMIC_ACQUIRE, "agent");
            xb_add(&bar[XB_XGEN(b.x)], 1u);
            asm volatile("s_waitcnt vmcnt(0)" ::: "memory");
        } else {
            XB_SPIN(xb_ld(&bar[XB_XGEN(b.x)]) == gen, bar);
            __builtin_amdgcn_fence(__ATOMIC_ACQUIRE, "agent");
            asm volatile("s_waitcnt vmcnt(0)" ::: "memory");
        }
    }
    __syncthreads();
}

__device__ __forceinline__ Gemm mk_gemm(const bf16_t* A, int lda, const bf16_t* Bt, int ldb, int K, int nM, int nN, int nb = 1, size_t sA = 0, size_t sB = 0) {
    Gemm g; g.A = A; g.Bt = Bt; g.lda = lda; g.ldb = ldb; g.K = K; g.nM = nM; g.nN = nN; g.nb = nb; g.sA = sA; g.sB = sB; return g; }

__global__ __launch_bounds__(512, 2) void mega(Params p) {
    extern __shared__ __attribute__((aligned(16))) unsigned char shm[];
    LAS unsigned char* lds = (LAS unsigned char*)shm;
    cg::grid_group grid = cg::this_grid();
    volatile LAS unsigned* xst = (volatile LAS unsigned*)(lds + LDS_BYTES - 16);
    XcdBarrier xb; xb.bar = (unsigned*)(p.ws + SM_BAR); xb.x = 0; xb.st = xst;
    if (p.ph_hi - p.ph_lo > 1) { if (threadIdx.x == 0) { xst[0] = 0u; xst[1] = 0u; } __syncthreads(); xb = xcd_barrier_post((unsigned*)(p.ws + SM_BAR), xst); }
#pragma nounroll
    for (int ph = p.ph_lo; ph < p.ph_hi; ++ph) {
        unsigned char* ws = p.ws; asm volatile("" : "+s"(ws));
        const int l = ph == 0 ? 0 : (ph - 1) / 14, kind = ph == 0 ? 0 : (ph - 1) % 14 + 1;
        bf16_t* W = (bf16_t*)(ws + WS_W); bf16_t* H = (bf16_t*)(ws + WS_H);
        bf16_t* HID = (bf16_t*)(ws + B_HID); bf16_t* Y = (bf16_t*)(ws + B_Y); bf16_t* A2 = (bf16_t*)(ws + B_A2);
        bf16_t* Y1 = (bf16_t*)(ws + B_Y1); bf16_t* Mb = (bf16_t*)(ws + B_M);
        unsigned char* ob = (unsigned char*)p.out; asm volatile("" : "+s"(ob));
        bf16_t* YS5 = (bf16_t*)(ob + O_YS5); const float* RSp = (const float*)(ws + SM_RS);
        const float* ng = p.in[2]; const float* gl_ = ng + l * 6 * DM;
#ifdef PROBE_MASK
        for (int rep = 0, reps = ((PROBE_MASK >> kind) & 1) ? 2 : 1; rep < reps; ++rep)
#endif
        switch (kind) {
        case 0:
            PREP(0) cvt_ffn(p, shm, 0, 0); s5_stage1(p, 0);
            PREP(1) norm_rows(p, 0, 0.f, nullptr);
            break;
        case 1: case 12: {
            EpiSwiglu e; e.O = HID; e.rs = RSp; gemm_phase(lds, mk_gemm(H, LDX, W + W_13, LDX, DM, MT / 256, 44), e);
        } break;
        case 2: case 13: {
            EpiBf16 e; e.O = Y; e.ldc = DM; gemm_phase(lds, mk_gemm(HID, DFF, W + W_2, DFF, DFF, MT / 256, 8), e);
        } break;
        case 3:
            PREP(0) cvt_mixer(p, shm, l);
            s5_stage2(p, l);
            norm_rows(p, 1, 0.5f, gl_ + 1 * DM);
            if ((PROBE2 >> 1) & 1) norm_rows(p, 1, 0.0f, gl_ + 1 * DM);
            break;
        case 4: {
            EpiWin e; e.ws = ws; e.rs = RSp; gemm_phase(lds, mk_gemm(H, LDX, W + W_IN, LDX, DM, MT / 256, 54), e);
        } break;
        case 5: {
            PREP(3) { EpiS e; e.S = (float*)(ob + O_S); gemm_phase(lds, mk_gemm(A2, 512, (const bf16_t*)(ws + SM_G), 256, 256, NSUB / 256, 1, 64, (size_t)NSUB * 512, 65536), e); }
            __syncthreads();
            PREP(4) lru_items<0>(p, shm, l);
            attn_items(p, shm);
        } break;
        case 6:
            PREP(5) { lru_carry(p); s5_bscan(p, shm); attn_combine(p); }
            s5_stage3(p, l);
            break;
        case 7: {
            PREP(3) { EpiY e; e.Y1 = Y1; gemm_phase(lds, mk_gemm(A2, 512, (const bf16_t*)(ws + SM_Y), 512, 512, NSUB / 256, 1, 64, (size_t)NSUB * 512, 131072), e); }
            __syncthreads();
            lru_items<1>(p, shm, l);
        } break;
        case 8: {
            EpiGlu e; e.Y1 = Y1; e.O = YS5; e.bias = p.in[20] + l * 1024; gemm_phase(lds, mk_gemm(Y1, 1024, W + W_GLU, 1024, 1024, MT / 256, 4), e);
        } break;
        case 9: {
            { EpiMerge<true> e; e.Gt = (const bf16_t*)(ws + B_GA); e.Mo = Mb; gemm_phase(lds, mk_gemm((const bf16_t*)(ws + B_GL), 1024, W + W_BRL, 1024, 1024, MT / 256, 8), e); }
            { EpiMerge<false> e; e.Gt = (const bf16_t*)(ws + B_GB); e.Mo = Mb; gemm_phase(lds, mk_gemm(YS5, 1024, W + W_BRS, 1024, 1024, MT / 256, 8), e); }
            { EpiMerge<false> e; e.Gt = (const bf16_t*)(ws + B_GC); e.Mo = Mb; gemm_phase(lds, mk_gemm((const bf16_t*)(ws + B_YATT), 512, W + W_BRA, 512, 512, MT / 256, 8), e); }
        } break;
        case 10: {
            EpiBf16 e; e.O = Y; e.ldc = DM; gemm_phase(lds, mk_gemm(Mb, DM, W + W_OUT, DM, DM, MT / 256, 8), e);
        } break;
        case 11:
            PREP(0) cvt_ffn(p, shm, l, 1);
            norm_rows(p, 1, 1.0f, gl_ + 3 * DM);
            if ((PROBE2 >> 1) & 1) norm_rows(p, 1, 0.0f, gl_ + 3 * DM);
            break;
        default:
            if (l == 0) { PREP(0) cvt_ffn(p, shm, 1, 0); s5_stage1(p, 1); }
            norm_rows(p, l == 0 ? 1 : 2, 0.5f, gl_ + 5 * DM);
            break;
        }
        if (ph + 1 < p.ph_hi) { if (p.ph_hi > 4096) grid.sync(); else xcd_barrier(xb); }
    }
}
constexpr int N_PHASES = 1 + 2 * 14;

extern "C" void kernel_launch(void* const* d_in, const int* in_sizes, int n_in, void* d_out, int out_size, void* d_ws, size_t ws_size, hipStream_t stream) {
    static int grid = 0;
    if (grid == 0) {
        if (n_in != 29 || ws_size < WS_END) { fprintf(stderr, "kernel_launch: need 29 inputs and %zu bytes of workspace (got %d, %zu)\n", (size_t)WS_END, n_in, ws_size); grid = -1; return; }
        if (hipFuncSetAttribute((const void*)mega, hipFuncAttributeMaxDynamicSharedMemorySize, LDS_BYTES) != hipSuccess) { fprintf(stderr, "hipFuncSetAttribute failed\n"); grid = -1; return; }
        int dev = 0, cus = 0, per_cu = 0;
        (void)hipGetDevice(&dev); (void)hipDeviceGetAttribute(&cus, hipDeviceAttributeMultiprocessorCount, dev);
        (void)hipOccupancyMaxActiveBlocksPerMultiprocessor(&per_cu, (const void*)mega, 512, LDS_BYTES);
        if (per_cu < 1) per_cu = 1;
        (void)hipGetLastError();
        grid = cus * 1;
    }
    if (grid < 0) return;
    Params p{};
    for (int i = 0; i < 29; ++i) p.in[i] = (const float*)d_in[i];
    p.out = (float*)d_out; p.ws = (unsigned char*)d_ws;
#if ONE_LAUNCH
    p.ph_lo = 0; p.ph_hi = N_PHASES;
    if (hipMemsetAsync((char*)d_ws + SM_BAR, 0, XCD_BAR_WORDS * sizeof(unsigned), stream) != hipSuccess) { fprintf(stderr, "memset of the barrier words failed\n"); return; }
    void* args[] = {&p};
    hipError_t e = hipLaunchCooperativeKernel((void*)mega, dim3(grid), dim3(512), args, LDS_BYTES, stream);
    if (e != hipSuccess) fprintf(stderr, "cooperative launch failed: %s (grid %d)\n", hipGetErrorString(e), grid);
#else
    for (int ph = 0; ph < N_PHASES; ++ph) { p.ph_lo = ph; p.ph_hi = ph + 1; hipLaunchKernelGGL(mega, dim3(grid), dim3(512), LDS_BYTES, stream, p); }
#endif
}
```

Measured before the change: 11.93 ms.

## Batch global loads ahead of compute and prefetch epilogue row scales across kernel stages

The per-row RMS scale used in the GEMM epilogues is now prefetched into registers before the K loop, so it is not loaded after the MMAs finish. Epilogues now use explicit global-address-space loads and stores, with nontemporal stores for the SwiGLU and window outputs. Many elementwise, S5 setup, scan and attention loops are restructured to issue all their loads first, behind a compiler memory barrier, so the latencies overlap. The register-held prefetch and batched loads raise VGPR pressure, and nontemporal stores can hurt if the next stage reads that data back from cache.

```diff
diff --git a/kernel.hip b/kernel.hip
--- a/kernel.hip
+++ b/kernel.hip
@@ -123,6 +123,8 @@
                 for (int n = 0; n < 2; ++n) acc[a][b][m][n] = (f32x4){0.f, 0.f, 0.f, 0.f};
     bf16x8 At[4][2], B0[2][2], B1[2][2];
     const char* cA = (const char*)(g.A + (size_t)cur.b * g.sA) + (size_t)cur.pm * tstepA; const char* cB = (const char*)(g.Bt + (size_t)cur.b * g.sB) + (size_t)cur.pn * tstepB;
+    float pre[8];
+    E.prefetch(pre, cur, wr, fr);
     PG8_STAGE(PG8_SB(0, 0), cB, voffB); PG8_STAGE(PG8_SA(0, 0), cA, voffA); PG8_STAGE(PG8_SB(0, 1), cB + hstepB, voffB); PG8_STAGE(PG8_SA(0, 1), cA + hstepA, voffA);
     if (wr == 1) PG8_BAR;
     PG8_WAIT_V(4); PG8_BAR;
@@ -153,7 +155,7 @@
             PG8_STAGE(PG8_SB(1, 1), b3 + hstepB, voffB);
             PG8_WAIT_V(6); PG8_BAR; PG8_MMA(1, 1, At, B1); PG8_BAR;
         }
-        E(acc, cur, wr, wc, fr, fq);
+        E(acc, cur, wr, wc, fr, fq, pre);
         if (!has_next) break;
 #pragma unroll
         for (int a = 0; a < 2; ++a)
@@ -164,6 +166,7 @@
 #pragma unroll
                     for (int n = 0; n < 2; ++n) acc[a][b][m][n] = (f32x4){0.f, 0.f, 0.f, 0.f};
         cur = nxt; cA = nA; cB = nB; ++ui;
+        E.prefetch(pre, cur, wr, fr);
     }
     PG8_WAIT_V(0);
     if (wr == 0) PG8_BAR;
@@ -180,30 +183,40 @@
 #undef PG8_SCHED
 }
 
+#define GAS __attribute__((address_space(1)))
+__device__ __forceinline__ u32x4 gld16(const void* p) { return *(const GAS u32x4*)(unsigned long long)p; }
+__device__ __forceinline__ void gst16(void* p, u32x4 v) { *(GAS u32x4*)(unsigned long long)p = v; }
+__device__ __forceinline__ void gst16nt(void* p, u32x4 v) { __builtin_nontemporal_store(v, (GAS u32x4*)(unsigned long long)p); }
 typedef const f32x4 (&AccRef)[2][2][4][2];
 __device__ __forceinline__ u32x4 pack8(f32x4 v0, f32x4 v1) { u32x4 w; w.x = cvt_pk_bf16(v0[0], v0[1]); w.y = cvt_pk_bf16(v0[2], v0[3]); w.z = cvt_pk_bf16(v1[0], v1[1]); w.w = cvt_pk_bf16(v1[2], v1[3]); return w; }
 __device__ __forceinline__ void unpack8(u32x4 w, f32x4& v0, f32x4& v1) { v0 = (f32x4){bflo(w.x), bfhi(w.x), bflo(w.y), bfhi(w.y)}; v1 = (f32x4){bflo(w.z), bfhi(w.z), bflo(w.w), bfhi(w.w)}; }
 
 struct EpiSwiglu {
     static constexpr bool PERM = true; bf16_t* O; const float* rs;
-    __device__ __forceinline__ void operator()(AccRef acc, const Unit& u, int wr, int wc, int fr, int fq) const {
+    __device__ __forceinline__ void prefetch(float (&pre)[8], const Unit& u, int wr, int fr) const {
+#pragma unroll
+        for (int i = 0; i < 8; ++i) pre[i] = rs[u.pm * BM + wr * 64 + fr + (i >> 2) * HALF + (i & 3) * 16]; }
+    __device__ __forceinline__ void operator()(AccRef acc, const Unit& u, int wr, int wc, int fr, int fq, const float (&pre)[8]) const {
         const int row0 = u.pm * BM + wr * 64 + fr, col = u.pn * 128 + wc * 32 + 8 * fq;
 #pragma unroll
         for (int ai = 0; ai < 2; ++ai)
 #pragma unroll
             for (int m = 0; m < 4; ++m) {
-                f32x4 v0, v1; const float r = rs[row0 + ai * HALF + m * 16], rn = r * -1.4426950408889634f, r2 = r * r;
+                f32x4 v0, v1; const float r = pre[ai * 4 + m], rn = r * -1.4426950408889634f, r2 = r * r;
                 { const f32x4 a0 = acc[ai][0][m][0], a1 = acc[ai][0][m][1], b0 = acc[ai][1][m][0], b1 = acc[ai][1][m][1];
                   const f32x2 o0 = swiglu2((f32x2){a0[0], a0[1]}, (f32x2){b0[0], b0[1]}, rn, r2), o1 = swiglu2((f32x2){a0[2], a0[3]}, (f32x2){b0[2], b0[3]}, rn, r2);
                   const f32x2 o2 = swiglu2((f32x2){a1[0], a1[1]}, (f32x2){b1[0], b1[1]}, rn, r2), o3 = swiglu2((f32x2){a1[2], a1[3]}, (f32x2){b1[2], b1[3]}, rn, r2);
                   v0 = (f32x4){o0.x, o0.y, o1.x, o1.y}; v1 = (f32x4){o2.x, o2.y, o3.x, o3.y}; }
-                *(u32x4*)(O + (size_t)(row0 + ai * HALF + m * 16) * DFF + col) = pack8(v0, v1);
+                gst16nt(O + (size_t)(row0 + ai * HALF + m * 16) * DFF + col, pack8(v0, v1));
             }
     }
 };
 struct EpiBf16 {
     static constexpr bool PERM = true; bf16_t* O; int ldc;
-    __device__ __forceinline__ void operator()(AccRef acc, const Unit& u, int wr, int wc, int fr, int fq) const {
+    __device__ __forceinline__ void prefetch(float (&pre)[8], const Unit&, int, int) const {
+#pragma unroll
+        for (int i = 0; i < 8; ++i) pre[i] = 0.f; }
+    __device__ __forceinline__ void operator()(AccRef acc, const Unit& u, int wr, int wc, int fr, int fq, const float (&pre)[8]) const {
         const int row0 = u.pm * BM + wr * 64 + fr, col0 = u.pn * BM + wc * 32 + 8 * fq;
 #pragma unroll
         for (int ai = 0; ai < 2; ++ai)
@@ -211,12 +224,15 @@
             for (int m = 0; m < 4; ++m)
 #pragma unroll
                 for (int bj = 0; bj < 2; ++bj)
-                    *(u32x4*)(O + (size_t)(row0 + ai * HALF + m * 16) * ldc + col0 + bj * HALF) = pack8(acc[ai][bj][m][0], acc[ai][bj][m][1]);
+                    gst16(O + (size_t)(row0 + ai * HALF + m * 16) * ldc + col0 + bj * HALF, pack8(acc[ai][bj][m][0], acc[ai][bj][m][1]));
     }
 };
 struct EpiWin {
     static constexpr bool PERM = true; unsigned char* ws; const float* rs;
-    __device__ __forceinline__ void operator()(AccRef acc, const Unit& u, int wr, int wc, int fr, int fq) const {
+    __device__ __forceinline__ void prefetch(float (&pre)[8], const Unit& u, int wr, int fr) const {
+#pragma unroll
+        for (int i = 0; i < 8; ++i) pre[i] = rs[u.pm * BM + wr * 64 + fr + (i >> 2) * HALF + (i & 3) * 16]; }
+    __device__ __forceinline__ void operator()(AccRef acc, const Unit& u, int wr, int wc, int fr, int fq, const float (&pre)[8]) const {
         const int pn = u.pn; int act, ld, cb; size_t base;
         if (pn < 4) { act = 0; ld = 1024; cb = pn * 256; base = B_XL; }
         else if (pn < 8) { act = 1; ld = 1024; cb = (pn - 4) * 256; base = B_GL; }
@@ -236,7 +252,7 @@
 #pragma unroll
                 for (int bj = 0; bj < 2; ++bj) {
                     const int row = row0 + ai * HALF + m * 16, col = col0 + bj * HALF;
-                    const float r = rs[row]; f32x4 v0 = acc[ai][bj][m][0], v1 = acc[ai][bj][m][1];
+                    const float r = pre[ai * 4 + m]; f32x4 v0 = acc[ai][bj][m][0], v1 = acc[ai][bj][m][1];
                     if (act == 1) { v0 *= r; v1 *= r;
                         const f32x2 o0 = gelu2((f32x2){v0[0], v0[1]}), o1 = gelu2((f32x2){v0[2], v0[3]}), o2 = gelu2((f32x2){v1[0], v1[1]}), o3 = gelu2((f32x2){v1[2], v1[3]});
                         v0 = (f32x4){o0.x, o0.y, o1.x, o1.y}; v1 = (f32x4){o2.x, o2.y, o3.x, o3.y}; }
@@ -247,13 +263,16 @@
                     size_t off;
                     if (act == 2) off = ((size_t)(col >> 4) * NSUB + (row >> 4)) * 512 + (row & 15) * 16 + (col & 15);
                     else off = (size_t)row * ld + col;
-                    *(u32x4*)(O + off) = pack8(v0, v1);
+                    gst16nt(O + off, pack8(v0, v1));
                 }
     }
 };
 struct EpiS {
     static constexpr bool PERM = false; float* S;
-    __device__ __forceinline__ void operator()(AccRef acc, const Unit& u, int wr, int wc, int fr, int fq) const {
+    __device__ __forceinline__ void prefetch(float (&pre)[8], const Unit&, int, int) const {
+#pragma unroll
+        for (int i = 0; i < 8; ++i) pre[i] = 0.f; }
+    __device__ __forceinline__ void operator()(AccRef acc, const Unit& u, int wr, int wc, int fr, int fq, const float (&pre)[8]) const {
         const int row0 = u.pm * BM + wr * 64 + fr, col0 = wc * 32 + 4 * fq;
         float* base = S + (size_t)u.b * NSUB * 256;
 #pragma unroll
@@ -269,7 +288,10 @@
 };
 struct EpiY {
     static constexpr bool PERM = true; bf16_t* Y1;
-    __device__ __forceinline__ void operator()(AccRef acc, const Unit& u, int wr, int wc, int fr, int fq) const {
+    __device__ __forceinline__ void prefetch(float (&pre)[8], const Unit&, int, int) const {
+#pragma unroll
+        for (int i = 0; i < 8; ++i) pre[i] = 0.f; }
+    __device__ __forceinline__ void operator()(AccRef acc, const Unit& u, int wr, int wc, int fr, int fq, const float (&pre)[8]) const {
         const int row0 = u.pm * BM + wr * 64 + fr, n0 = wc * 32 + 8 * fq;
 #pragma unroll
         for (int ai = 0; ai < 2; ++ai)
@@ -281,48 +303,64 @@
                     f32x4 v0 = acc[ai][bj][m][0], v1 = acc[ai][bj][m][1];
 #pragma unroll
                     for (int q = 0; q < 4; ++q) { v0[q] = gelu_t(v0[q]); v1[q] = gelu_t(v1[q]); }
-                    *(u32x4*)(Y1 + (size_t)tok * 1024 + u.b * 16 + (nn & 15)) = pack8(v0, v1);
+                    gst16(Y1 + (size_t)tok * 1024 + u.b * 16 + (nn & 15), pack8(v0, v1));
                 }
     }
 };
 struct EpiGlu {
     static constexpr bool PERM = true; const bf16_t* Y1; bf16_t* O; const float* bias;
-    __device__ __forceinline__ void operator()(AccRef acc, const Unit& u, int wr, int wc, int fr, int fq) const {
+    __device__ __forceinline__ void prefetch(float (&pre)[8], const Unit&, int, int) const {
+#pragma unroll
+        for (int i = 0; i < 8; ++i) pre[i] = 0.f; }
+    __device__ __forceinline__ void operator()(AccRef acc, const Unit& u, int wr, int wc, int fr, int fq, const float (&pre)[8]) const {
         const int row0 = u.pm * BM + wr * 64 + fr, col0 = u.pn * BM + wc * 32 + 8 * fq;
-#pragma unroll
-        for (int bj = 0; bj < 2; ++bj) {
-            const int col = col0 + bj * HALF;
-            const f32x4 b0 = *(const f32x4*)(bias + col), b1 = *(const f32x4*)(bias + col + 4);
-#pragma unroll
-            for (int ai = 0; ai < 2; ++ai)
-#pragma unroll
-                for (int m = 0; m < 4; ++m) {
-                    const size_t off = (size_t)(row0 + ai * HALF + m * 16) * 1024 + col;
-                    f32x4 y0, y1v; unpack8(*(const u32x4*)(Y1 + off), y0, y1v);
-                    f32x4 v0 = acc[ai][bj][m][0] + b0, v1 = acc[ai][bj][m][1] + b1;
+        f32x4 bv[2][2];
+#pragma unroll
+        for (int bj = 0; bj < 2; ++bj) { bv[bj][0] = *(const GAS f32x4*)(unsigned long long)(bias + col0 + bj * HALF); bv[bj][1] = *(const GAS f32x4*)(unsigned long long)(bias + col0 + bj * HALF + 4); }
+#pragma unroll
+        for (int ai = 0; ai < 2; ++ai) {
+            u32x4 yv[4][2];
+#pragma unroll
+            for (int m = 0; m < 4; ++m)
+#pragma unroll
+                for (int bj = 0; bj < 2; ++bj) yv[m][bj] = gld16(Y1 + (size_t)(row0 + ai * HALF + m * 16) * 1024 + col0 + bj * HALF);
+#pragma unroll
+            for (int m = 0; m < 4; ++m)
+#pragma unroll
+                for (int bj = 0; bj < 2; ++bj) {
+                    f32x4 y0, y1v; unpack8(yv[m][bj], y0, y1v);
+                    f32x4 v0 = acc[ai][bj][m][0] + bv[bj][0], v1 = acc[ai][bj][m][1] + bv[bj][1];
 #pragma unroll
                     for (int q = 0; q < 4; ++q) { v0[q] = y0[q] * sigm(v0[q]); v1[q] = y1v[q] * sigm(v1[q]); }
-                    *(u32x4*)(O + off) = pack8(v0, v1);
+                    gst16(O + (size_t)(row0 + ai * HALF + m * 16) * 1024 + col0 + bj * HALF, pack8(v0, v1));
                 }
         }
     }
 };
 template <bool FIRST> struct EpiMerge {
     static constexpr bool PERM = true; const bf16_t* Gt; bf16_t* Mo;
-    __device__ __forceinline__ void operator()(AccRef acc, const Unit& u, int wr, int wc, int fr, int fq) const {
+    __device__ __forceinline__ void prefetch(float (&pre)[8], const Unit&, int, int) const {
+#pragma unroll
+        for (int i = 0; i < 8; ++i) pre[i] = 0.f; }
+    __device__ __forceinline__ void operator()(AccRef acc, const Unit& u, int wr, int wc, int fr, int fq, const float (&pre)[8]) const {
         const int row0 = u.pm * BM + wr * 64 + fr, col0 = u.pn * BM + wc * 32 + 8 * fq;
 #pragma unroll
-        for (int ai = 0; ai < 2; ++ai)
+        for (int ai = 0; ai < 2; ++ai) {
+            u32x4 gv[4][2], mv[4][2];
 #pragma unroll
             for (int m = 0; m < 4; ++m)
 #pragma unroll
-                for (int bj = 0; bj < 2; ++bj) {
-                    const size_t off = (size_t)(row0 + ai * HALF + m * 16) * 2048 + col0 + bj * HALF;
-                    f32x4 g0, g1; unpack8(*(const u32x4*)(Gt + off), g0, g1);
+                for (int bj = 0; bj < 2; ++bj) { const size_t off = (size_t)(row0 + ai * HALF + m * 16) * 2048 + col0 + bj * HALF;
+                    gv[m][bj] = gld16(Gt + off); mv[m][bj] = FIRST ? (u32x4){0u, 0u, 0u, 0u} : gld16(Mo + off); }
+#pragma unroll
+            for (int m = 0; m < 4; ++m)
+#pragma unroll
+                for (int bj = 0; bj < 2; ++bj) { const size_t off = (size_t)(row0 + ai * HALF + m * 16) * 2048 + col0 + bj * HALF;
+                    f32x4 g0, g1; unpack8(gv[m][bj], g0, g1);
                     f32x4 v0 = g0 * acc[ai][bj][m][0], v1 = g1 * acc[ai][bj][m][1];
-                    if (!FIRST) { f32x4 p0, p1; unpack8(*(const u32x4*)(Mo + off), p0, p1); v0 += p0; v1 += p1; }
-                    *(u32x4*)(Mo + off) = pack8(v0, v1);
-                }
+                    if (!FIRST) { f32x4 p0, p1; unpack8(mv[m][bj], p0, p1); v0 += p0; v1 += p1; }
+                    gst16(Mo + off, pack8(v0, v1)); }
+        }
     }
 };
 
@@ -337,6 +375,7 @@
           f32x4 v[8];
 #pragma unroll
           for (int q = 0; q < 4; ++q) { v[2 * q] = *(const f32x4*)(s + q * 64); v[2 * q + 1] = *(const f32x4*)(s + q * 64 + 4); }
+          asm volatile("" ::: "memory");
 #pragma unroll
           for (int q = 0; q < 4; ++q)
 #pragma unroll
@@ -375,17 +414,22 @@
             const float* xr = row < 8192 ? p.in[0] + (size_t)row * DM : p.in[1] + (size_t)(row - 8192) * DM;
 #pragma unroll
             for (int c = 0; c < 4; ++c) { xv[2 * c] = *(const f32x4*)(xr + (c * 64 + lane) * 8); xv[2 * c + 1] = *(const f32x4*)(xr + (c * 64 + lane) * 8 + 4); }
+            asm volatile("" ::: "memory");
         } else {
-            f32x4 yv[8]; float ss = 0.f;
-#pragma unroll
-            for (int c = 0; c < 4; ++c) { unpack8(*(const u32x4*)(X + (size_t)row * LDX + (c * 64 + lane) * 8), xv[2 * c], xv[2 * c + 1]); unpack8(*(const u32x4*)(Y + (size_t)row * DM + (c * 64 + lane) * 8), yv[2 * c], yv[2 * c + 1]); }
+            f32x4 yv[8]; float ss = 0.f; u32x4 xw[4], yw[4]; f32x4 gq[8];
+#pragma unroll
+            for (int c = 0; c < 4; ++c) { xw[c] = *(const u32x4*)(X + (size_t)row * LDX + (c * 64 + lane) * 8); yw[c] = *(const u32x4*)(Y + (size_t)row * DM + (c * 64 + lane) * 8); }
+#pragma unroll
+            for (int c = 0; c < 4; ++c) { gq[2 * c] = *(const f32x4*)(gpost + (c * 64 + lane) * 8); gq[2 * c + 1] = *(const f32x4*)(gpost + (c * 64 + lane) * 8 + 4); }
+            asm volatile("" ::: "memory");
+#pragma unroll
+            for (int c = 0; c < 4; ++c) { unpack8(xw[c], xv[2 * c], xv[2 * c + 1]); unpack8(yw[c], yv[2 * c], yv[2 * c + 1]); }
 #pragma unroll
             for (int c = 0; c < 8; ++c) ss += yv[c][0] * yv[c][0] + yv[c][1] * yv[c][1] + yv[c][2] * yv[c][2] + yv[c][3] * yv[c][3];
             ss = wave_sum(ss);
             const float rs = rsqrtf(ss * (1.0f / DM) + RMS_EPS) * scale;
 #pragma unroll
-            for (int c = 0; c < 4; ++c) { const f32x4 g0 = *(const f32x4*)(gpost + (c * 64 + lane) * 8), g1 = *(const f32x4*)(gpost + (c * 64 + lane) * 8 + 4);
-                xv[2 * c] += yv[2 * c] * g0 * rs; xv[2 * c + 1] += yv[2 * c + 1] * g1 * rs; }
+            for (int c = 0; c < 4; ++c) { xv[2 * c] += yv[2 * c] * gq[2 * c] * rs; xv[2 * c + 1] += yv[2 * c + 1] * gq[2 * c + 1] * rs; }
         }
         if (mode == 2) {
 #pragma unroll
@@ -406,10 +450,15 @@
     float2* Apow = (float2*)(p.ws + SM_APOW); float2* Bbar = (float2*)(p.ws + SM_BBAR);
     for (int idx = lbid() * 512 + ltid(); idx < 8192; idx += gridDim.x * 512) {
         const float lr = p.in[11][l * 8192 + idx], li = p.in[12][l * 8192 + idx], dt = expf(p.in[13][l * 128 + (idx >> 6)]);
+        f32x4 br4[4], bi4[4];
+#pragma unroll
+        for (int c = 0; c < 4; ++c) { br4[c] = *(const f32x4*)(p.in[14] + (size_t)l * 131072 + idx * 16 + c * 4); bi4[c] = *(const f32x4*)(p.in[15] + (size_t)l * 131072 + idx * 16 + c * 4); }
+        asm volatile("" ::: "memory");
         float ar = 1.f, ai = 0.f;
         for (int k = 0; k < 18; ++k) { const float mag = expf((float)k * lr * dt); float s, c; sincosf((float)k * li * dt, &s, &c); Apow[idx * 18 + k] = make_float2(mag * c, mag * s); if (k == 1) { ar = mag * c; ai = mag * s; } }
         const float den = lr * lr + li * li, cr = ((ar - 1.0f) * lr + ai * li) / den, ci = (ai * lr - (ar - 1.0f) * li) / den;
-        for (int c = 0; c < 16; ++c) { const float br = p.in[14][(size_t)l * 131072 + idx * 16 + c], bi = p.in[15][(size_t)l * 131072 + idx * 16 + c];
+#pragma unroll
+        for (int c = 0; c < 16; ++c) { const float br = br4[c >> 2][c & 3], bi = bi4[c >> 2][c & 3];
             Bbar[idx * 16 + c] = make_float2(cr * br - ci * bi, cr * bi + ci * br); }
     }
 }
@@ -421,19 +470,28 @@
     for (int o = t0; o < 524288; o += gs) {
         const int c2 = o & 15, c = (o >> 4) & 15, k = (o >> 8) & 15, dg = o >> 12;
         float acc = 0.f;
-        for (int pp = 0; pp < 64; ++pp) { const int sidx = dg * 64 + pp; const float2 A = Apow[sidx * 18 + k], Bb = Bbar[sidx * 16 + c2];
-            const float Cr = cre[(dg * 16 + c) * 64 + pp], Ci = cim[(dg * 16 + c) * 64 + pp];
-            const float abr = A.x * Bb.x - A.y * Bb.y, abi = A.x * Bb.y + A.y * Bb.x; acc += Cr * abr - Ci * abi; }
+        for (int p0 = 0; p0 < 64; p0 += 8) {
+            float2 A[8], Bb[8]; float Cr[8], Ci[8];
+#pragma unroll
+            for (int q = 0; q < 8; ++q) { const int sidx = dg * 64 + p0 + q; A[q] = Apow[sidx * 18 + k]; Bb[q] = Bbar[sidx * 16 + c2]; Cr[q] = cre[(dg * 16 + c) * 64 + p0 + q]; Ci[q] = cim[(dg * 16 + c) * 64 + p0 + q]; }
+            asm volatile("" ::: "memory");
+#pragma unroll
+            for (int q = 0; q < 8; ++q) { const float abr = A[q].x * Bb[q].x - A[q].y * Bb[q].y, abi = A[q].x * Bb[q].y + A[q].y * Bb[q].x; acc += Cr[q] * abr - Ci[q] * abi; }
+        }
         Kd[o] = acc;
     }
-    for (int o = t0; o < 64 * 65536; o += gs) {
-        const int kk = o & 255, n = (o >> 8) & 255, g = o >> 16;
-        { const int d = n >> 7, ri = (n >> 6) & 1, pp = n & 63, s = kk >> 4, c2 = kk & 15, e = d == 0 ? 15 - s : s; const int sidx = (d * 64 + g) * 64 + pp;
-          const float2 A = Apow[sidx * 18 + e], Bb = Bbar[sidx * 16 + c2];
-          Gm[o] = f2bf(ri ? A.x * Bb.y + A.y * Bb.x : A.x * Bb.x - A.y * Bb.y); }
-        { const int tau = n >> 4, c = n & 15, d = kk >> 7, ri = (kk >> 6) & 1, pp = kk & 63, e = d == 0 ? tau + 1 : 16 - tau; const int sidx = (d * 64 + g) * 64 + pp;
-          const float2 A = Apow[sidx * 18 + e]; const float Cr = cre[((d * 64 + g) * 16 + c) * 64 + pp], Ci = cim[((d * 64 + g) * 16 + c) * 64 + pp];
-          Ym[((size_t)g * 256 + n) * 512 + 256 + kk] = f2bf(ri ? -(Cr * A.y + Ci * A.x) : Cr * A.x - Ci * A.y); }
+    for (int ob = t0; ob < 64 * 65536; ob += 4 * gs) {
+        float2 A1[4], B1[4], A2v[4]; float Cr[4], Ci[4];
+#pragma unroll
+        for (int q = 0; q < 4; ++q) { const int o = min(ob + q * gs, 64 * 65536 - 1); const int kk = o & 255, n = (o >> 8) & 255, g = o >> 16;
+            { const int d = n >> 7, pp = n & 63, s = kk >> 4, c2 = kk & 15, e = d == 0 ? 15 - s : s; const int sidx = (d * 64 + g) * 64 + pp; A1[q] = Apow[sidx * 18 + e]; B1[q] = Bbar[sidx * 16 + c2]; }
+            { const int tau = n >> 4, c = n & 15, d = kk >> 7, pp = kk & 63, e = d == 0 ? tau + 1 : 16 - tau; const int sidx = (d * 64 + g) * 64 + pp;
+              A2v[q] = Apow[sidx * 18 + e]; Cr[q] = cre[((d * 64 + g) * 16 + c) * 64 + pp]; Ci[q] = cim[((d * 64 + g) * 16 + c) * 64 + pp]; } }
+        asm volatile("" ::: "memory");
+#pragma unroll
+        for (int q = 0; q < 4; ++q) { const int o = ob + q * gs; if (o >= 64 * 65536) break; const int kk = o & 255, n = (o >> 8) & 255, g = o >> 16;
+            Gm[o] = f2bf(((n >> 6) & 1) ? A1[q].x * B1[q].y + A1[q].y * B1[q].x : A1[q].x * B1[q].x - A1[q].y * B1[q].y);
+            Ym[((size_t)g * 256 + n) * 512 + 256 + kk] = f2bf(((kk >> 6) & 1) ? -(Cr[q] * A2v[q].y + Ci[q] * A2v[q].x) : Cr[q] * A2v[q].x - Ci[q] * A2v[q].y); }
     }
     for (int o = t0; o < 262144; o += gs) {
         const int i = o & 63, j = (o >> 6) & 63, n = (o >> 12) & 15, gate = (o >> 16) & 1, d = o >> 17;
@@ -443,13 +501,18 @@
 }
 __device__ void s5_stage3(const Params& p, int l) {
     const float* Kd = (const float*)(p.ws + SM_KD); bf16_t* Ym = (bf16_t*)(p.ws + SM_Y); const float* Dk = p.in[18] + l * 1024;
-    for (int o = lbid() * 512 + ltid(); o < 64 * 65536; o += gridDim.x * 512) {
-        const int kk = o & 255, n = (o >> 8) & 255, g = o >> 16, s = kk >> 4, c2 = kk & 15, tau = n >> 4, c = n & 15;
-        float v = 0.f;
-        if (s <= tau) v += Kd[((0 * 64 + g) * 16 + (tau - s)) * 256 + c * 16 + c2];
-        if (s >= tau) v += Kd[((1 * 64 + g) * 16 + (s - tau)) * 256 + c * 16 + c2];
-        if (s == tau && c == c2) v += Dk[g * 16 + c];
-        Ym[((size_t)g * 256 + n) * 512 + kk] = f2bf(v);
+    const int gs = gridDim.x * 512;
+    for (int ob = lbid() * 512 + ltid(); ob < 64 * 65536; ob += 4 * gs) {
+        float kf[4], kr[4], dd[4];
+#pragma unroll
+        for (int q = 0; q < 4; ++q) { const int o = min(ob + q * gs, 64 * 65536 - 1); const int kk = o & 255, n = (o >> 8) & 255, g = o >> 16, s = kk >> 4, c2 = kk & 15, tau = n >> 4, c = n & 15;
+            const int df = s <= tau ? tau - s : 0, dr = s >= tau ? s - tau : 0;
+            kf[q] = Kd[((0 * 64 + g) * 16 + df) * 256 + c * 16 + c2]; kr[q] = Kd[((1 * 64 + g) * 16 + dr) * 256 + c * 16 + c2]; dd[q] = Dk[g * 16 + c]; }
+        asm volatile("" ::: "memory");
+#pragma unroll
+        for (int q = 0; q < 4; ++q) { const int o = ob + q * gs; if (o >= 64 * 65536) break; const int kk = o & 255, n = (o >> 8) & 255, g = o >> 16, s = kk >> 4, c2 = kk & 15, tau = n >> 4, c = n & 15;
+            float v = 0.f; if (s <= tau) v += kf[q]; if (s >= tau) v += kr[q]; if (s == tau && c == c2) v += dd[q];
+            Ym[((size_t)g * 256 + n) * 512 + kk] = f2bf(v); }
     }
 }
 __device__ void s5_bscan(const Params& p, unsigned char* shm) {
@@ -468,6 +531,7 @@
                 float sr[16], si[16];
 #pragma unroll
                 for (int u = 0; u < 16; ++u) { const int j = d ? (j0 + 127 - (jb + u)) : (j0 + jb + u); sr[u] = Sg[(size_t)j * 256]; si[u] = Sg[(size_t)j * 256 + 64]; }
+                asm volatile("" ::: "memory");
 #pragma unroll
                 for (int u = 0; u < 16; ++u) { const float nr = A16.x * xr - A16.y * xi + sr[u], ni = A16.x * xi + A16.y * xr + si[u]; xr = nr; xi = ni; }
             }
@@ -484,6 +548,7 @@
             float sr[16], si[16];
 #pragma unroll
             for (int u = 0; u < 16; ++u) { const int j = d ? (j0 + 127 - (jb + u)) : (j0 + jb + u); sr[u] = Sg[(size_t)j * 256]; si[u] = Sg[(size_t)j * 256 + 64]; }
+            asm volatile("" ::: "memory");
 #pragma unroll
             for (int u = 0; u < 16; ++u) { const int j = d ? (j0 + 127 - (jb + u)) : (j0 + jb + u);
                 Xg[(size_t)j * 512] = f2bf(xr); Xg[(size_t)j * 512 + 64] = f2bf(xi);
@@ -534,8 +599,10 @@
         const size_t go = (size_t)(t0 + (tid >> 3)) * 1024 + n * 64 + (tid & 7) * 8;
         const size_t so = (size_t)(ck * 2 + ((tid >> 6) & 1)) * 1024 + n * 64 + (tid & 63);
         if (PASS == 1) { glv = *(const u32x4*)(GL + go); cin = CIN[so]; }
+        asm volatile("" ::: "memory");
         __syncthreads();
         if (it + G_ < total) LRU_LOAD(it + G_);
+        asm volatile("" ::: "memory");
         { const int j = tid & 63;
 #pragma unroll
           for (int i = 0; i < 8; ++i) { const int t = (tid >> 6) + 8 * i;
@@ -600,6 +667,7 @@
             float a[8], h[8];
 #pragma unroll
             for (int u = 0; u < 8; ++u) { const int k = d ? (k0 + nk - 1 - (kb + u)) : (k0 + kb + u); a[u] = SA[(size_t)(k * 2 + d) * 1024 + ch]; h[u] = SH[(size_t)(k * 2 + d) * 1024 + ch]; }
+            asm volatile("" ::: "memory");
 #pragma unroll
             for (int u = 0; u < 8; ++u) { const int k = d ? (k0 + nk - 1 - (kb + u)) : (k0 + kb + u); CIN[(size_t)(k * 2 + d) * 1024 + ch] = carry; carry = a[u] * carry + h[u]; }
         }
@@ -642,6 +710,7 @@
         const bf16x8 aq0 = q0r, aq1 = q1r;
         __syncthreads();
         if (it + G_ < total) ATT_LOAD(it + G_);
+        asm volatile("" ::: "memory");
         const float* bs = BT + G.hd * 132;
         f32x4 s[9];
 #pragma unroll
@@ -697,9 +766,9 @@
         const float l0 = LSE[(size_t)tok * 24 + h], l1 = LSE[(size_t)tok * 24 + 8 + h], l2 = LSE[(size_t)tok * 24 + 16 + h];
         const float m = fmaxf(l0, fmaxf(l1, l2)); float w0 = __expf(l0 - m), w1 = __expf(l1 - m), w2 = __expf(l2 - m); const float inv = 1.0f / (w0 + w1 + w2); w0 *= inv; w1 *= inv; w2 *= inv;
         f32x4 a0, a1, b0, b1, c0, c1;
-        unpack8(*(const u32x4*)(Ab + (size_t)tok * 1536 + h * 64 + c8 * 8), a0, a1);
-        unpack8(*(const u32x4*)(Ab + (size_t)tok * 1536 + (8 + h) * 64 + c8 * 8), b0, b1);
-        unpack8(*(const u32x4*)(Ab + (size_t)tok * 1536 + (16 + h) * 64 + c8 * 8), c0, c1);
+        const u32x4 ua = *(const u32x4*)(Ab + (size_t)tok * 1536 + h * 64 + c8 * 8), ub = *(const u32x4*)(Ab + (size_t)tok * 1536 + (8 + h) * 64 + c8 * 8), uc = *(const u32x4*)(Ab + (size_t)tok * 1536 + (16 + h) * 64 + c8 * 8);
+        asm volatile("" ::: "memory");
+        unpack8(ua, a0, a1); unpack8(ub, b0, b1); unpack8(uc, c0, c1);
         *(u32x4*)(YA + (size_t)tok * 512 + h * 64 + c8 * 8) = pack8(a0 * w0 + b0 * w1 + c0 * w2, a1 * w0 + b1 * w1 + c1 * w2);
     }
 }
```

Measured after the change: 11.36 ms. 1.05x faster.
